# Performance work log

Hardware: AMD Instinct MI355X
Metric: run time of the kernel (lower is better)

The kernel has to match this reference:

```python
"""Hybrid streaming encoder trunk: one inference step, DEPTH=2 layers of parallel head groups.

Each layer: x <- x + W_out( concat[ A(h) * silu(gA), B(h) * silu(gB), C(h) * silu(gC) ] ),
where h = RMSNorm(x) and a single combined input projection W_in produces every
branch input (q/k/v/gates) as a partition of its output columns:
  A: chunk-band attention (own chunk + 8 previous chunks of CHUNK=64 frames) with a learned
     per-head bias indexed by clipped relative distance (no rotary; A has its own scheme)
  B: short gated conv  B * conv_w3( C * h_in ), depthwise width-3 causal convolution
  C: differential attention  (softmax(Q1K1) - lambda softmax(Q2K2)) V, per-head RMSNorm,
     scaled by (1 - lambda_init), partial rotary (theta 500000) on the first quarter of each
     q/k map's dims, block-causal chunk mask over the whole past
A final RMSNorm follows the last layer.

Inputs:
  x_prompt   (BATCH, SEQ, D_MODEL)         first frames of new streams, positions 0..SEQ-1
  x_sample   (DEC_BATCH, DEC_SEQ, D_MODEL) next frames of running streams, positions PAST_LEN..
  cache_a_k, cache_a_v (DEPTH, DEC_BATCH, A_WIN, A_HEADS, HEAD_DIM), A_WIN = min(8*CHUNK, PAST_LEN)
  state_conv (DEPTH, DEC_BATCH, CONV_WIDTH-1, B_WIDTH)   last conv input rows (C*h_in)
  cache_c_k  (DEPTH, DEC_BATCH, PAST_LEN, C_HEADS, 2, C_QK_DIM)   rotated keys of both maps
  cache_c_v  (DEPTH, DEC_BATCH, PAST_LEN, C_HEADS, C_V_DIM)
  weights: norm_g (DEPTH, D_MODEL), w_in (DEPTH, D_MODEL, D_IN_PROJ), w_out (DEPTH, D_MIX, D_MODEL),
    rel_bias (DEPTH, A_HEADS, 2*REL_CLIP+1), conv_w (DEPTH, CONV_WIDTH, B_WIDTH),
    lam_q1/lam_k1/lam_q2/lam_k2 (DEPTH, C_QK_DIM), subln_g (DEPTH, C_V_DIM), final_g (D_MODEL,)

Returns the tuple:
  y_prompt (BATCH, SEQ, D_MODEL), y_sample (DEC_BATCH, DEC_SEQ, D_MODEL),
  new_a_k_prompt, new_a_v_prompt (DEPTH, BATCH, min(8*CHUNK, SEQ), A_HEADS, HEAD_DIM),
  new_conv_prompt (DEPTH, BATCH, CONV_WIDTH-1, B_WIDTH),
  new_c_k_prompt (DEPTH, BATCH, SEQ, C_HEADS, 2, C_QK_DIM),
  new_c_v_prompt (DEPTH, BATCH, SEQ, C_HEADS, C_V_DIM),
  new_a_k_sample, new_a_v_sample (DEPTH, DEC_BATCH, DEC_SEQ, A_HEADS, HEAD_DIM),
  new_conv_sample (DEPTH, DEC_BATCH, CONV_WIDTH-1, B_WIDTH),
  new_c_k_sample (DEPTH, DEC_BATCH, DEC_SEQ, C_HEADS, 2, C_QK_DIM),
  new_c_v_sample (DEPTH, DEC_BATCH, DEC_SEQ, C_HEADS, C_V_DIM)
"""
import math
import jax
import jax.numpy as jnp
from jax import lax
import numpy as np

D_MODEL = 1024
BATCH = 1
SEQ = 16384
DEPTH = 2
DEC_BATCH = 16
DEC_SEQ = 16
PAST_LEN = 4096

CHUNK = 64
D_MIX = 1024
HEAD_DIM = 64
A_HEADS = 8
A_PREV_CHUNKS = 8
REL_CLIP = 128
B_WIDTH = 256
CONV_WIDTH = 3
C_HEADS = 4
C_QK_DIM = 32
C_V_DIM = 64
C_WIDTH = 256
ROPE_DIMS = 8
ROPE_THETA = 500000.0
Q_BLOCK = 128
NORM_EPS = 1e-6
SUBLN_EPS = 1e-5
SPLITS = (512, 512, 512, 512, 256, 256, 256, 256, 256, 256, 256, 256)
D_IN_PROJ = 4096


def rmsnorm(x, g, eps=NORM_EPS):
    xf = x.astype(jnp.float32)
    y = xf * lax.rsqrt(jnp.mean(xf * xf, axis=-1, keepdims=True) + eps)
    return (y * g.astype(jnp.float32)).astype(x.dtype)


def split_projection(h, w_in):
    z = jnp.einsum('bsd,de->bse', h, w_in)
    bounds = np.cumsum(np.array(SPLITS))[:-1].tolist()
    return jnp.split(z, bounds, axis=-1)


def partial_rope(x, pos):
    half = ROPE_DIMS // 2
    inv_freq = ROPE_THETA ** (-jnp.arange(half, dtype=jnp.float32) * (2.0 / ROPE_DIMS))
    ang = pos.astype(jnp.float32)[:, None] * inv_freq[None, :]
    cos = jnp.cos(ang)[:, None, None, :]
    sin = jnp.sin(ang)[:, None, None, :]
    xr = x[..., :ROPE_DIMS].astype(jnp.float32)
    x1, x2 = xr[..., :half], xr[..., half:]
    rot = jnp.concatenate([x1 * cos - x2 * sin, x2 * cos + x1 * sin], axis=-1).astype(x.dtype)
    return jnp.concatenate([rot, x[..., ROPE_DIMS:]], axis=-1)


def rel_bias_lookup(table, dist):
    idx = jnp.clip(dist, -REL_CLIP, REL_CLIP) + REL_CLIP
    return table.astype(jnp.float32)[:, idx]


def band_attention_prompt(q, k, v, rel_bias):
    B, S, H, Dh = q.shape
    nc = S // CHUNK
    band = (A_PREV_CHUNKS + 1) * CHUNK
    pad = ((0, 0), (A_PREV_CHUNKS * CHUNK, 0), (0, 0), (0, 0))
    kp = jnp.pad(k, pad).reshape(B, nc + A_PREV_CHUNKS, CHUNK, H, Dh)
    vp = jnp.pad(v, pad).reshape(B, nc + A_PREV_CHUNKS, CHUNK, H, Dh)
    kb = jnp.concatenate([kp[:, j:j + nc] for j in range(A_PREV_CHUNKS + 1)], axis=2)
    vb = jnp.concatenate([vp[:, j:j + nc] for j in range(A_PREV_CHUNKS + 1)], axis=2)
    qc = q.reshape(B, nc, CHUNK, H, Dh)
    s = jnp.einsum('bcqhd,bckhd->bchqk', qc, kb).astype(jnp.float32) * (Dh ** -0.5)
    r = jnp.arange(band)
    dist = jnp.arange(CHUNK)[:, None] + A_PREV_CHUNKS * CHUNK - r[None, :]
    s = s + rel_bias_lookup(rel_bias, dist)[None, None]
    key_pos = jnp.arange(nc)[:, None] * CHUNK - A_PREV_CHUNKS * CHUNK + r[None, :]
    s = jnp.where((key_pos >= 0)[None, :, None, None, :], s, -jnp.inf)
    p = jax.nn.softmax(s, axis=-1).astype(v.dtype)
    o = jnp.einsum('bchqk,bckhd->bcqhd', p, vb)
    return o.reshape(B, S, H * Dh)


def band_attention_sample(q, k, v, cache_k, cache_v, rel_bias):
    B, T, H, Dh = q.shape
    W = cache_k.shape[1]
    kk = jnp.concatenate([cache_k, k], axis=1)
    vv = jnp.concatenate([cache_v, v], axis=1)
    s = jnp.einsum('bqhd,bkhd->bhqk', q, kk).astype(jnp.float32) * (Dh ** -0.5)
    dist = jnp.arange(T)[:, None] + W - jnp.arange(W + T)[None, :]
    s = s + rel_bias_lookup(rel_bias, dist)[None]
    p = jax.nn.softmax(s, axis=-1).astype(v.dtype)
    o = jnp.einsum('bhqk,bkhd->bqhd', p, vv)
    return o.reshape(B, T, H * Dh)


def causal_conv(up, w, T):
    out = up[:, 0:T] * w[0]
    for j in range(1, CONV_WIDTH):
        out = out + up[:, j:j + T] * w[j]
    return out


def diff_lambda(lq1, lk1, lq2, lk2, lam_init):
    f = lambda a: a.astype(jnp.float32)
    return jnp.exp(jnp.sum(f(lq1) * f(lk1))) - jnp.exp(jnp.sum(f(lq2) * f(lk2))) + lam_init


def diff_combine(s, lam, v):
    p = jax.nn.softmax(s, axis=-1)
    a = p[:, :, 0] - lam * p[:, :, 1]
    return jnp.einsum('bhqk,bkhe->bqhe', a.astype(v.dtype), v)


def diff_attention_prompt(q, k, v, lam):
    B, S, H, _, d = q.shape
    nb = S // Q_BLOCK
    q_blocks = jnp.moveaxis(q.reshape(B, nb, Q_BLOCK, H, 2, d), 1, 0)
    key_chunk = jnp.arange(S) // CHUNK

    def one_block(args):
        qb, bi = args
        q_chunk = (bi * Q_BLOCK + jnp.arange(Q_BLOCK)) // CHUNK
        s = jnp.einsum('bqhmd,bkhmd->bhmqk', qb, k).astype(jnp.float32) * (d ** -0.5)
        s = jnp.where((key_chunk[None, :] <= q_chunk[:, None])[None, None, None], s, -jnp.inf)
        return diff_combine(s, lam, v)

    o = lax.map(one_block, (q_blocks, jnp.arange(nb)))
    return jnp.moveaxis(o, 0, 1).reshape(B, S, H, -1)


def diff_attention_sample(q, k, v, cache_k, cache_v, lam):
    d = q.shape[-1]
    kk = jnp.concatenate([cache_k, k], axis=1)
    vv = jnp.concatenate([cache_v, v], axis=1)
    s = jnp.einsum('bqhmd,bkhmd->bhmqk', q, kk).astype(jnp.float32) * (d ** -0.5)
    return diff_combine(s, lam, vv)


def merge_branches(o_a, a_g, o_b, b_g, o_c, c_g, w_out):
    y = jnp.concatenate([o_a * jax.nn.silu(a_g), o_b * jax.nn.silu(b_g), o_c * jax.nn.silu(c_g)], axis=-1)
    return jnp.einsum('bse,ed->bsd', y, w_out)


def prompt_layer(x, g, w_in, w_out, rel_bias, conv_w, subln_g, lam, lam_init):
    B, S, _ = x.shape
    h = rmsnorm(x, g)
    a_q, a_k, a_v, a_g, b_b, b_c, b_h, b_g, c_q, c_k, c_v, c_g = split_projection(h, w_in)
    k = a_k.reshape(B, S, A_HEADS, HEAD_DIM)
    v = a_v.reshape(B, S, A_HEADS, HEAD_DIM)
    o_a = band_attention_prompt(a_q.reshape(B, S, A_HEADS, HEAD_DIM), k, v, rel_bias)
    keep = min(A_PREV_CHUNKS * CHUNK, S)
    up = jnp.pad(b_c * b_h, ((0, 0), (CONV_WIDTH - 1, 0), (0, 0)))
    o_b = b_b * causal_conv(up, conv_w, S)
    pos = jnp.arange(S)
    cq = partial_rope(c_q.reshape(B, S, C_HEADS, 2, C_QK_DIM), pos)
    ck = partial_rope(c_k.reshape(B, S, C_HEADS, 2, C_QK_DIM), pos)
    cv = c_v.reshape(B, S, C_HEADS, C_V_DIM)
    o = diff_attention_prompt(cq, ck, cv, lam)
    o_c = (rmsnorm(o, subln_g, SUBLN_EPS) * (1.0 - lam_init)).reshape(B, S, C_WIDTH)
    y = x + merge_branches(o_a, a_g, o_b, b_g, o_c, c_g, w_out)
    return y, (k[:, S - keep:], v[:, S - keep:], up[:, -(CONV_WIDTH - 1):], ck, cv)


def sample_layer(x, ca_k, ca_v, c_conv, cc_k, cc_v, g, w_in, w_out, rel_bias, conv_w, subln_g, lam, lam_init):
    B, T, _ = x.shape
    past = cc_k.shape[1]
    h = rmsnorm(x, g)
    a_q, a_k, a_v, a_g, b_b, b_c, b_h, b_g, c_q, c_k, c_v, c_g = split_projection(h, w_in)
    k = a_k.reshape(B, T, A_HEADS, HEAD_DIM)
    v = a_v.reshape(B, T, A_HEADS, HEAD_DIM)
    o_a = band_attention_sample(a_q.reshape(B, T, A_HEADS, HEAD_DIM), k, v, ca_k, ca_v, rel_bias)
    up = jnp.concatenate([c_conv, b_c * b_h], axis=1)
    o_b = b_b * causal_conv(up, conv_w, T)
    pos = past + jnp.arange(T)
    cq = partial_rope(c_q.reshape(B, T, C_HEADS, 2, C_QK_DIM), pos)
    ck = partial_rope(c_k.reshape(B, T, C_HEADS, 2, C_QK_DIM), pos)
    cv = c_v.reshape(B, T, C_HEADS, C_V_DIM)
    o = diff_attention_sample(cq, ck, cv, cc_k, cc_v, lam)
    o_c = (rmsnorm(o, subln_g, SUBLN_EPS) * (1.0 - lam_init)).reshape(B, T, C_WIDTH)
    y = x + merge_branches(o_a, a_g, o_b, b_g, o_c, c_g, w_out)
    return y, (k, v, up[:, -(CONV_WIDTH - 1):], ck, cv)


def setup_inputs(seed: int = 0) -> dict:
    key = jax.random.key(seed)
    ks = jax.random.split(key, 20)
    a_win = min(A_PREV_CHUNKS * CHUNK, PAST_LEN)

    def nrm(k, shape, scale=1.0):
        return scale * jax.random.normal(k, shape, dtype=jnp.float32)

    return {
        'x_prompt': nrm(ks[0], (BATCH, SEQ, D_MODEL)),
        'x_sample': nrm(ks[1], (DEC_BATCH, DEC_SEQ, D_MODEL)),
        'cache_a_k': nrm(ks[2], (DEPTH, DEC_BATCH, a_win, A_HEADS, HEAD_DIM)),
        'cache_a_v': nrm(ks[3], (DEPTH, DEC_BATCH, a_win, A_HEADS, HEAD_DIM)),
        'state_conv': nrm(ks[4], (DEPTH, DEC_BATCH, CONV_WIDTH - 1, B_WIDTH)),
        'cache_c_k': nrm(ks[5], (DEPTH, DEC_BATCH, PAST_LEN, C_HEADS, 2, C_QK_DIM)),
        'cache_c_v': nrm(ks[6], (DEPTH, DEC_BATCH, PAST_LEN, C_HEADS, C_V_DIM)),
        'norm_g': 1.0 + nrm(ks[7], (DEPTH, D_MODEL), 0.05),
        'w_in': nrm(ks[8], (DEPTH, D_MODEL, D_IN_PROJ), D_MODEL ** -0.5),
        'w_out': nrm(ks[9], (DEPTH, D_MIX, D_MODEL), D_MIX ** -0.5),
        'rel_bias': nrm(ks[10], (DEPTH, A_HEADS, 2 * REL_CLIP + 1), 0.2),
        'conv_w': nrm(ks[11], (DEPTH, CONV_WIDTH, B_WIDTH), CONV_WIDTH ** -0.5),
        'lam_q1': nrm(ks[12], (DEPTH, C_QK_DIM), 0.1),
        'lam_k1': nrm(ks[13], (DEPTH, C_QK_DIM), 0.1),
        'lam_q2': nrm(ks[14], (DEPTH, C_QK_DIM), 0.1),
        'lam_k2': nrm(ks[15], (DEPTH, C_QK_DIM), 0.1),
        'subln_g': 1.0 + nrm(ks[16], (DEPTH, C_V_DIM), 0.05),
        'final_g': 1.0 + nrm(ks[17], (D_MODEL,), 0.05),
    }


def reference(x_prompt, x_sample, cache_a_k, cache_a_v, state_conv, cache_c_k, cache_c_v,
              norm_g, w_in, w_out, rel_bias, conv_w, lam_q1, lam_k1, lam_q2, lam_k2, subln_g, final_g):
    xp, xs = x_prompt, x_sample
    p_ak, p_av, p_conv, p_ck, p_cv = [], [], [], [], []
    s_ak, s_av, s_conv, s_ck, s_cv = [], [], [], [], []
    for l in range(DEPTH):
        lam_init = 0.8 - 0.6 * math.exp(-0.3 * l)
        lam = diff_lambda(lam_q1[l], lam_k1[l], lam_q2[l], lam_k2[l], lam_init)
        xp, (ak, av, cs, ck, cv) = prompt_layer(xp, norm_g[l], w_in[l], w_out[l], rel_bias[l],
                                                conv_w[l], subln_g[l], lam, lam_init)
        p_ak.append(ak); p_av.append(av); p_conv.append(cs); p_ck.append(ck); p_cv.append(cv)
        xs, (ak, av, cs, ck, cv) = sample_layer(xs, cache_a_k[l], cache_a_v[l], state_conv[l],
                                                cache_c_k[l], cache_c_v[l], norm_g[l], w_in[l], w_out[l],
                                                rel_bias[l], conv_w[l], subln_g[l], lam, lam_init)
        s_ak.append(ak); s_av.append(av); s_conv.append(cs); s_ck.append(ck); s_cv.append(cv)
    y_prompt = rmsnorm(xp, final_g)
    y_sample = rmsnorm(xs, final_g)
    return (y_prompt, y_sample,
            jnp.stack(p_ak), jnp.stack(p_av), jnp.stack(p_conv), jnp.stack(p_ck), jnp.stack(p_cv),
            jnp.stack(s_ak), jnp.stack(s_av), jnp.stack(s_conv), jnp.stack(s_ck), jnp.stack(s_cv))
```

## Files before the change

kernel.hip:

```cpp
#include <hip/hip_runtime.h>
#include <hip/hip_cooperative_groups.h>
#include <cstdio>
#include <cstdint>
namespace cg = cooperative_groups;
namespace pg8 {
#define PG8_LAS __attribute__((address_space(3)))
typedef unsigned short bf16_t;
typedef short bf16x8 __attribute__((ext_vector_type(8)));
typedef float f32x4 __attribute__((ext_vector_type(4)));
typedef unsigned u32x4 __attribute__((ext_vector_type(4)));
constexpr int BM = 256, BK = 64, HALF = 128, HTB = HALF * BK * 2  , STAGE_BYTES = 8 * HTB, NXCD = 8, WGM = 8;

__host__ __device__ __forceinline__ int lds_byte(int r, int c) { const int st = (r >> 4) * 2 + (c >> 5), rr = r & 15, cc = c & 31, ob = rr * 64 + cc * 2; return st * 1024 + (ob ^ (((ob >> 9) & 1) << 5)); }
__host__ __device__ __forceinline__ void stage_rc(int b, int& R, int& C) { const int st = b / 1024, sb = b % 1024, swz = sb ^ (((sb >> 9) & 1) << 5); R = (st >> 1) * 16 + swz / 64; C = (st & 1) * 32 + (swz % 64) / 2; }
__host__ __device__ __forceinline__ int perm32(int rho) { const int n = rho >> 4, i = rho & 15; return 8 * (i >> 2) + 4 * n + (i & 3); }

struct Unit { int pm, pn; };
struct Gemm { const bf16_t* A; const bf16_t* Bt; int M, N, K; };

struct StaticOrder {
    int nM, nN, nwg, G, c;
    __host__ __device__ void init(int M, int N, int G_, int c_) { nM = M / BM; nN = N / BM; nwg = nM * nN; G = G_; c = c_; }
    __host__ __device__ bool next(int i, Unit& u) const {
        const long L = (long)i * G + c; if (L >= nwg) return false;
        int wgid = (int)L; { const int q = nwg / NXCD, r = nwg % NXCD, xcd = wgid % NXCD, off = wgid / NXCD; wgid = (xcd < r ? xcd * (q + 1) : r * (q + 1) + (xcd - r) * q) + off; }
        const int nig = WGM * nN, gid = wgid / nig, fm = gid * WGM, gsz = (nM - fm) < WGM ? (nM - fm) : WGM;
        u.pm = fm + ((wgid % nig) % gsz); u.pn = (wgid % nig) / gsz; return true;
    }
    __device__ __forceinline__ void a_ready(const Unit&) const {}
    __device__ __forceinline__ void done(const Unit&) const {}
};
struct OneUnit {
    int pm, pn;
    __host__ __device__ bool next(int i, Unit& u) const { if (i) return false; u.pm = pm; u.pn = pn; return true; }
    __device__ __forceinline__ void a_ready(const Unit&) const {}
    __device__ __forceinline__ void done(const Unit&) const {}
};
__device__ __forceinline__ unsigned cvt_pk_bf16(float lo, float hi) { unsigned r; asm volatile("v_cvt_pk_bf16_f32 %0, %1, %2" : "=v"(r) : "v"(lo), "v"(hi)); return r; }
typedef float f32x2 __attribute__((ext_vector_type(2)));
constexpr float LOG2E = 1.4426950408889634f;
constexpr float SC_QA = 0.125f * LOG2E;
constexpr float SC_QC = 0.17677669529663687f * LOG2E;
constexpr int ZLD = 4096, MROWS = 16640, NPROMPT = 16384;
constexpr size_t WSO_MiB = 1u << 20;
constexpr size_t WSO_PANEL = 512 * 4  , WSO_CTL = 0, WSO_SSQ1 = 16384 * 4, WSO_SSQ2 = (16384 + 32768) * 4, WSO_SSQ0 = 1 * WSO_MiB, WSO_ROPE = 2 * WSO_MiB, WSO_WIN = 4 * WSO_MiB, WSO_WOUT = 20 * WSO_MiB, WSO_XB = 24 * WSO_MiB,
                 WSO_YMIX = 60 * WSO_MiB, WSO_X1 = 96 * WSO_MiB, WSO_Z = 164 * WSO_MiB, WSO_END = 296 * WSO_MiB;
constexpr size_t OO_Y = 0, OO_AKP = 17039360, OO_AVP = OO_AKP + 524288, OO_CONVP = OO_AVP + 524288, OO_CKP = OO_CONVP + 1024, OO_CVP = OO_CKP + 8388608,
                 OO_AKS = OO_CVP + 8388608, OO_AVS = OO_AKS + 262144, OO_CONVS = OO_AVS + 262144, OO_CKS = OO_CONVS + 16384, OO_CVS = OO_CKS + 131072, OO_END = OO_CVS + 131072;
__device__ __forceinline__ float silu_f(float x) { return x * __builtin_amdgcn_rcpf(1.0f + __builtin_amdgcn_exp2f(-x * LOG2E)); }
struct EpiIn {
    static constexpr bool PERM = true, AFTER_DRAIN = false;
    unsigned char* ws; float* out; int l;
    __device__ __forceinline__ void operator()(const f32x4 (&acc)[2][2][4][2], const Unit& u, int wr, int wc, int fr, int fq) const {
        const int pn = u.pn, pm = u.pm;
        bf16_t* Z = (bf16_t*)(ws + WSO_Z); const float* ssq = (const float*)(ws + (l == 0 ? WSO_SSQ0 : WSO_SSQ1)); const float* rope = (const float*)(ws + WSO_ROPE);
        float* o_ak_p = out + OO_AKP + (size_t)l * 262144; float* o_av_p = out + OO_AVP + (size_t)l * 262144; float* o_ak_s = out + OO_AKS + (size_t)l * 131072; float* o_av_s = out + OO_AVS + (size_t)l * 131072;
        float* o_ck_p = out + OO_CKP + (size_t)l * 4194304; float* o_cv_p = out + OO_CVP + (size_t)l * 4194304; float* o_ck_s = out + OO_CKS + (size_t)l * 65536; float* o_cv_s = out + OO_CVS + (size_t)l * 65536;
        const int rowl = wr * 64 + fr;
        const int colb = pn * BM + wc * 32 + 8 * fq;
        const bool rope_tile = (pn == 12 || pn == 13);
        const bool do_rope = rope_tile && fq == 0;
        const float sc = (pn < 2) ? SC_QA : (pn == 12 ? SC_QC : 1.f);
        const bool do_silu = (pn == 6 || pn == 7 || pn == 11 || pn == 15);
        float* ob = nullptr; int old = 0, ocol0 = 0;
        if (pn >= 2 && pn <= 5) { old = 512; ocol0 = (pn >= 4) ? 1024 : 512;
            if (pm == 64) ob = (pn >= 4) ? o_av_s : o_ak_s; else if (pm >= 62) ob = ((pn >= 4) ? o_av_p : o_ak_p) + (size_t)(pm - 62) * 256 * 512; }
        else if (pn == 13 || pn == 14) { old = 256; ocol0 = (pn == 13) ? 3328 : 3584;
            if (pm == 64) ob = (pn == 13) ? o_ck_s : o_cv_s; else ob = ((pn == 13) ? o_ck_p : o_cv_p) + (size_t)pm * 256 * 256; }
#pragma unroll
        for (int ai = 0; ai < 2; ++ai)
#pragma unroll
            for (int m = 0; m < 4; ++m) {
                const int rl = rowl + ai * HALF + m * 16, row = pm * BM + rl;
                const float rs = __builtin_amdgcn_rsqf(ssq[row] * (1.0f / 1024.0f) + 1e-6f);
                f32x4 rc = {1.f, 1.f, 1.f, 1.f}, rsn = {0.f, 0.f, 0.f, 0.f};
                if (do_rope) { rc = *(const f32x4*)(rope + (size_t)row * 8); rsn = *(const f32x4*)(rope + (size_t)row * 8 + 4); }
#pragma unroll
                for (int bj = 0; bj < 2; ++bj) {
                    f32x4 v0 = acc[ai][bj][m][0] * rs, v1 = acc[ai][bj][m][1] * rs;
                    const int col = colb + bj * HALF;
                    if (rope_tile) { const f32x4 a = v0 * rc - v1 * rsn, b = v1 * rc + v0 * rsn; v0 = a; v1 = b; }
                    if (ob) { float* op = ob + (size_t)rl * old + (col - ocol0); *(f32x4*)op = v0; *(f32x4*)(op + 4) = v1; }
                    if (do_silu) { v0 = (f32x4){silu_f(v0[0]), silu_f(v0[1]), silu_f(v0[2]), silu_f(v0[3])}; v1 = (f32x4){silu_f(v1[0]), silu_f(v1[1]), silu_f(v1[2]), silu_f(v1[3])}; }
                    v0 = v0 * sc; v1 = v1 * sc;
                    u32x4 w; w.x = cvt_pk_bf16(v0[0], v0[1]); w.y = cvt_pk_bf16(v0[2], v0[3]); w.z = cvt_pk_bf16(v1[0], v1[1]); w.w = cvt_pk_bf16(v1[2], v1[3]);
                    *(u32x4*)(Z + (size_t)row * ZLD + col) = w;
                }
                asm volatile("" ::: "memory");
            }
    }
};
struct EpiOut {
    static constexpr bool PERM = true, AFTER_DRAIN = false;
    unsigned char* ws; const float* x_p; const float* x_s; int l; const float* fg; float* yout;
    __device__ __forceinline__ void operator()(f32x4 (&acc)[2][2][4][2], const Unit& u, int wr, int wc, int fr, int fq) const {
        const int pm = u.pm; const int colb = u.pn * BM + wc * 32 + 8 * fq;
        float* X1 = (float*)(ws + WSO_X1) + (size_t)pm * BM * 1024; bf16_t* XB = (bf16_t*)(ws + WSO_XB) + (size_t)pm * BM * 1024; float* ssq = (float*)(ws + (l == 0 ? WSO_SSQ1 : WSO_SSQ2)) + pm * BM;
        const float* res = (l == 0) ? ((pm == 64) ? x_s : x_p + (size_t)pm * BM * 1024) : X1;
        const unsigned off0 = (unsigned)(wr * 64 + fr) * 1024u + (unsigned)colb;
        const bool fuse = (l == 1 && pm < 64);
#pragma unroll
        for (int ai = 0; ai < 2; ++ai)
#pragma unroll
            for (int m = 0; m < 4; ++m) {
                const unsigned offr = off0 + (unsigned)(ai * HALF + m * 16) * 1024u; float q = 0.f;
#pragma unroll
                for (int bj = 0; bj < 2; ++bj) { const unsigned off = offr + bj * HALF;
                    const f32x4 v0 = acc[ai][bj][m][0] + *(const f32x4*)(res + off), v1 = acc[ai][bj][m][1] + *(const f32x4*)(res + off + 4);
                    if (fuse) { acc[ai][bj][m][0] = v0; acc[ai][bj][m][1] = v1; }
                    else {
                        *(f32x4*)(X1 + off) = v0; *(f32x4*)(X1 + off + 4) = v1;
                        u32x4 w; w.x = cvt_pk_bf16(v0[0], v0[1]); w.y = cvt_pk_bf16(v0[2], v0[3]); w.z = cvt_pk_bf16(v1[0], v1[1]); w.w = cvt_pk_bf16(v1[2], v1[3]);
                        *(u32x4*)(XB + off) = w; }
                    q += (v0[0] * v0[0] + v0[1] * v0[1]) + (v0[2] * v0[2] + v0[3] * v0[3]) + (v1[0] * v1[0] + v1[1] * v1[1]) + (v1[2] * v1[2] + v1[3] * v1[3]);
                    asm volatile("" ::: "memory"); }
                q += __shfl_xor(q, 16); q += __shfl_xor(q, 32);
                if (fq == 0) atomicAdd(ssq + (wr * 64 + fr + ai * HALF + m * 16), q);
                asm volatile("" ::: "memory");
            }
        if (fuse) {
            unsigned* cnt = (unsigned*)(ws + WSO_PANEL) + 64 * pm;
            asm volatile("s_waitcnt vmcnt(0)" ::: "memory");
            if (__builtin_amdgcn_readfirstlane(fr + 16 * fq) == (fr + 16 * fq)) __hip_atomic_fetch_add(cnt, 1u, __ATOMIC_RELAXED, __HIP_MEMORY_SCOPE_AGENT);
            unsigned spins = 0;
            while (__hip_atomic_load(cnt, __ATOMIC_RELAXED, __HIP_MEMORY_SCOPE_AGENT) < 32u) { __builtin_amdgcn_s_sleep(2); if (++spins > (1u << 22)) break; }
            float* yo = yout + (size_t)pm * BM * 1024;
#pragma unroll
            for (int ai = 0; ai < 2; ++ai)
#pragma unroll
                for (int m = 0; m < 4; ++m) {
                    const int rl = wr * 64 + fr + ai * HALF + m * 16;
                    const float sq = __hip_atomic_load(ssq + rl, __ATOMIC_RELAXED, __HIP_MEMORY_SCOPE_AGENT);
                    const float rs = __builtin_amdgcn_rsqf(sq * (1.0f / 1024.0f) + 1e-6f);
                    const unsigned offr = off0 + (unsigned)(ai * HALF + m * 16) * 1024u;
#pragma unroll
                    for (int bj = 0; bj < 2; ++bj) {
                        const f32x4 g0 = *(const f32x4*)(fg + colb + bj * HALF), g1 = *(const f32x4*)(fg + colb + bj * HALF + 4);
                        *(f32x4*)(yo + offr + bj * HALF) = acc[ai][bj][m][0] * rs * g0; *(f32x4*)(yo + offr + bj * HALF + 4) = acc[ai][bj][m][1] * rs * g1;
                        asm volatile("" ::: "memory"); }
                }
        }
    }
};
template <class Epi, class Sched, bool ALIGN_EPI = false, bool SP2 = false>
__device__ __forceinline__ void gemm_phase(PG8_LAS unsigned char* lds, const Gemm g, const Sched& S, const Epi& E) {
    int tid_ = threadIdx.x; asm volatile("" : "+v"(tid_));
    const int tid = tid_, wid = __builtin_amdgcn_readfirstlane(tid >> 6), lane = tid & 63, wr = wid >> 2, wc = wid & 3, fr = lane & 15, fq = lane >> 4;
    const int K = g.K, nt = K / BK;
    unsigned voffA[2], voffB[2];
#pragma unroll
    for (int i = 0; i < 2; ++i) { int R, C; stage_rc(tid * 16 + i * 8192, R, C); const int Rb = Epi::PERM ? ((R & ~31) + perm32(R & 31)) : R;
        voffA[i] = (unsigned)(R * K + C) * 2u; voffB[i] = (unsigned)(Rb * K + C) * 2u; }
    const size_t kstep = (size_t)(BK * 2);
    const size_t hstep = (size_t)HALF * K * 2;
    const size_t tstep = 2 * hstep;
    const unsigned ldsw = (unsigned)wid * 1024u;
    const int aoff = lds_byte(wr * 64 + fr, fq * 8), boff = lds_byte(wc * 32 + fr, fq * 8);
#define PG8_SA(b, h) (((b) * 2 + (h)) * HTB)
#define PG8_SB(b, h) ((4 + (b) * 2 + (h)) * HTB)
#define PG8_STAGE(bufoff, gbase, voff) do { _Pragma("unroll") for (int _i = 0; _i < 2; ++_i) \
        __builtin_amdgcn_global_load_lds((const unsigned*)((const char*)(gbase) + (voff)[_i]), (PG8_LAS unsigned*)(lds + (bufoff) + ldsw + _i * 8192), 16, 0, 0); } while (0)
#define PG8_LDA(dst, b, h) do { _Pragma("unroll") for (int m = 0; m < 4; ++m) _Pragma("unroll") for (int k = 0; k < 2; ++k) dst[m][k] = *(const PG8_LAS bf16x8*)(lds + PG8_SA(b, h) + aoff + m * 2048 + k * 1024); } while (0)
#define PG8_LDB(dst, b, h) do { _Pragma("unroll") for (int n = 0; n < 2; ++n) _Pragma("unroll") for (int k = 0; k < 2; ++k) dst[n][k] = *(const PG8_LAS bf16x8*)(lds + PG8_SB(b, h) + boff + n * 2048 + k * 1024); } while (0)
#define PG8_MMA(ai, bj, At, Bt) do { __builtin_amdgcn_s_setprio(1); _Pragma("unroll") for (int m = 0; m < 4; ++m) _Pragma("unroll") for (int n = 0; n < 2; ++n) _Pragma("unroll") for (int k = 0; k < 2; ++k) \
        acc[ai][bj][m][n] = __builtin_amdgcn_mfma_f32_16x16x32_bf16(Bt[n][k], At[m][k], acc[ai][bj][m][n], 0, 0, 0); __builtin_amdgcn_s_setprio(0); } while (0)
#define PG8_WAIT_V(n) asm volatile("s_waitcnt vmcnt(" #n ")" ::: "memory")
#define PG8_WAIT_L(n) asm volatile("s_waitcnt lgkmcnt(" #n ")" ::: "memory")
#define PG8_BAR __builtin_amdgcn_s_barrier()
#define PG8_SCHED __builtin_amdgcn_sched_barrier(0)
    Unit cur, nxt; int ui = 0;
    if (!S.next(0, cur)) return;
    f32x4 acc[2][2][4][2];
#pragma unroll
    for (int a = 0; a < 2; ++a)
#pragma unroll
        for (int b = 0; b < 2; ++b)
#pragma unroll
            for (int m = 0; m < 4; ++m)
#pragma unroll
                for (int n = 0; n < 2; ++n) acc[a][b][m][n] = (f32x4){0.f, 0.f, 0.f, 0.f};
    bf16x8 At[4][2], B0[2][2], B1[2][2];
    const char* cA = (const char*)g.A + (size_t)cur.pm * tstep; const char* cB = (const char*)g.Bt + (size_t)cur.pn * tstep;
    S.a_ready(cur);
    if constexpr (SP2) {
        PG8_STAGE(PG8_SB(0, 0), cB, voffB); PG8_STAGE(PG8_SB(0, 1), cB + hstep, voffB); PG8_STAGE(PG8_SA(0, 0), cA, voffA); PG8_STAGE(PG8_SA(0, 1), cA + hstep, voffA);
        if (wr == 1) PG8_BAR;
        PG8_WAIT_V(2); PG8_BAR;
        PG8_STAGE(PG8_SB(1, 0), cB + kstep, voffB); PG8_STAGE(PG8_SA(1, 0), cA + kstep, voffA); PG8_STAGE(PG8_SB(1, 1), cB + hstep + kstep, voffB);
        PG8_WAIT_V(6); PG8_BAR;
    } else {
        PG8_STAGE(PG8_SB(0, 0), cB, voffB); PG8_STAGE(PG8_SA(0, 0), cA, voffA); PG8_STAGE(PG8_SB(0, 1), cB + hstep, voffB); PG8_STAGE(PG8_SA(0, 1), cA + hstep, voffA);
        if (wr == 1) PG8_BAR;
        PG8_WAIT_V(4); PG8_BAR;
        PG8_STAGE(PG8_SB(1, 0), cB + kstep, voffB); PG8_STAGE(PG8_SA(1, 0), cA + kstep, voffA); PG8_STAGE(PG8_SB(1, 1), cB + hstep + kstep, voffB);
        PG8_WAIT_V(6); PG8_BAR;
    }
    for (;;) {
        const bool has_next = S.next(ui + 1, nxt);
        const char* nA = has_next ? (const char*)g.A + (size_t)nxt.pm * tstep : cA; const char* nB = has_next ? (const char*)g.Bt + (size_t)nxt.pn * tstep : cB;
        for (int t = 0; t < nt; t += 2) {
            const bool last = (t == nt - 2);
            const char* a1 = cA + (size_t)(t + 1) * kstep;
            const char* a2 = last ? nA : cA + (size_t)(t + 2) * kstep; const char* b2 = last ? nB : cB + (size_t)(t + 2) * kstep;
            const char* a3 = a2 + kstep; const char* b3 = b2 + kstep;
            if (last && has_next) S.a_ready(nxt);
            if constexpr (SP2) {
            PG8_LDB(B0, 0, 0); PG8_LDB(B1, 0, 1); PG8_SCHED; PG8_LDA(At, 0, 0); PG8_STAGE(PG8_SA(1, 1), a1 + hstep, voffA);
            PG8_WAIT_V(8); PG8_WAIT_L(0); PG8_BAR; PG8_MMA(0, 0, At, B0); PG8_MMA(0, 1, At, B1); PG8_BAR; PG8_SCHED;
            PG8_LDA(At, 0, 1); PG8_STAGE(PG8_SB(0, 0), b2, voffB); PG8_STAGE(PG8_SB(0, 1), b2 + hstep, voffB); PG8_STAGE(PG8_SA(0, 0), a2, voffA);
            PG8_WAIT_V(8); PG8_WAIT_L(0); PG8_BAR; PG8_MMA(1, 0, At, B0); PG8_MMA(1, 1, At, B1); PG8_BAR; PG8_SCHED;
            PG8_LDB(B0, 1, 0); PG8_LDB(B1, 1, 1); PG8_SCHED; PG8_LDA(At, 1, 0); PG8_STAGE(PG8_SA(0, 1), a2 + hstep, voffA);
            PG8_WAIT_V(8); PG8_WAIT_L(0); PG8_BAR; PG8_MMA(0, 0, At, B0); PG8_MMA(0, 1, At, B1); PG8_BAR; PG8_SCHED;
            PG8_LDA(At, 1, 1); PG8_STAGE(PG8_SB(1, 0), b3, voffB); PG8_STAGE(PG8_SB(1, 1), b3 + hstep, voffB); PG8_STAGE(PG8_SA(1, 0), a3, voffA);
            PG8_WAIT_V(8); PG8_WAIT_L(0); PG8_BAR; PG8_MMA(1, 0, At, B0); PG8_MMA(1, 1, At, B1); PG8_BAR; PG8_SCHED;
            } else {
            PG8_LDB(B0, 0, 0); PG8_SCHED; PG8_LDA(At, 0, 0); PG8_STAGE(PG8_SA(1, 1), a1 + hstep, voffA);
            PG8_WAIT_L(8); PG8_BAR; PG8_WAIT_L(0); PG8_MMA(0, 0, At, B0); PG8_BAR; PG8_SCHED;
            PG8_LDB(B1, 0, 1); PG8_STAGE(PG8_SB(0, 0), b2, voffB);
            PG8_BAR; PG8_WAIT_L(0); PG8_MMA(0, 1, At, B1); PG8_BAR;
            PG8_LDA(At, 0, 1); PG8_STAGE(PG8_SA(0, 0), a2, voffA);
            PG8_BAR; PG8_WAIT_L(0); PG8_MMA(1, 0, At, B0); PG8_BAR; PG8_SCHED;
            PG8_STAGE(PG8_SB(0, 1), b2 + hstep, voffB);
            PG8_WAIT_V(6); PG8_BAR; PG8_MMA(1, 1, At, B1); PG8_BAR;
            PG8_LDB(B0, 1, 0); PG8_SCHED; PG8_LDA(At, 1, 0); PG8_STAGE(PG8_SA(0, 1), a2 + hstep, voffA);
            PG8_WAIT_L(8); PG8_BAR; PG8_WAIT_L(0); PG8_MMA(0, 0, At, B0); PG8_BAR; PG8_SCHED;
            PG8_LDB(B1, 1, 1); PG8_STAGE(PG8_SB(1, 0), b3, voffB);
            PG8_BAR; PG8_WAIT_L(0); PG8_MMA(0, 1, At, B1); PG8_BAR;
            PG8_LDA(At, 1, 1); PG8_STAGE(PG8_SA(1, 0), a3, voffA);
            PG8_BAR; PG8_WAIT_L(0); PG8_MMA(1, 0, At, B0); PG8_BAR; PG8_SCHED;
            PG8_STAGE(PG8_SB(1, 1), b3 + hstep, voffB);
            PG8_WAIT_V(6); PG8_BAR; PG8_MMA(1, 1, At, B1); PG8_BAR;
            }
        }
        if constexpr (ALIGN_EPI) { if (wr == 0) PG8_BAR; }
        if constexpr (!Epi::AFTER_DRAIN) { E(acc, cur, wr, wc, fr, fq); S.done(cur); }
        if (!has_next) break;
#pragma unroll
        for (int a = 0; a < 2; ++a)
#pragma unroll
            for (int b = 0; b < 2; ++b)
#pragma unroll
                for (int m = 0; m < 4; ++m)
#pragma unroll
                    for (int n = 0; n < 2; ++n) acc[a][b][m][n] = (f32x4){0.f, 0.f, 0.f, 0.f};
        cur = nxt; cA = nA; cB = nB; ++ui;
        if constexpr (ALIGN_EPI) { if (wr == 1) PG8_BAR; }
    }
    PG8_WAIT_V(0);
    if constexpr (!ALIGN_EPI) { if (wr == 0) PG8_BAR; }
    PG8_BAR;
    if constexpr (Epi::AFTER_DRAIN) { E.fused(acc, cur, wr, wc, fr, fq, lds, wid, lane); S.done(cur); }
#undef PG8_SA
#undef PG8_SB
#undef PG8_STAGE
#undef PG8_LDA
#undef PG8_LDB
#undef PG8_MMA
#undef PG8_WAIT_V
#undef PG8_WAIT_L
#undef PG8_BAR
#undef PG8_SCHED
}
}
#define LAS __attribute__((address_space(3)))
typedef unsigned short bf16_t;
typedef LAS unsigned char* ldsp;
typedef short bf16x8 __attribute__((ext_vector_type(8)));
typedef short s16x4 __attribute__((ext_vector_type(4)));
typedef float f32x16 __attribute__((ext_vector_type(16)));
typedef float f32x4 __attribute__((ext_vector_type(4)));
typedef float f32x2 __attribute__((ext_vector_type(2)));
typedef unsigned u32x4 __attribute__((ext_vector_type(4)));
typedef unsigned u32x2 __attribute__((ext_vector_type(2)));
typedef __bf16 bf16x2_t __attribute__((ext_vector_type(2)));
using pg8::ZLD; using pg8::MROWS; using pg8::NPROMPT; using pg8::LOG2E;
__device__ __forceinline__ int crow(int r, int hi) { return (r & 3) + 8 * (r >> 2) + 4 * hi; }
__device__ __forceinline__ unsigned cvtpk(float lo, float hi) { f32x2 v = {lo, hi}; bf16x2_t b = __builtin_convertvector(v, bf16x2_t); return __builtin_bit_cast(unsigned, b); }
__device__ __forceinline__ float bf_lo(unsigned w) { return __uint_as_float(w << 16); }
__device__ __forceinline__ float bf_hi(unsigned w) { return __uint_as_float(w & 0xffff0000u); }
__device__ __forceinline__ float xhalf_max(float m) { auto rr = __builtin_amdgcn_permlane32_swap(__float_as_uint(m), __float_as_uint(m), false, false); return fmaxf(__uint_as_float(rr[0]), __uint_as_float(rr[1])); }
__device__ __forceinline__ float xhalf_sum(float m) { auto rr = __builtin_amdgcn_permlane32_swap(__float_as_uint(m), __float_as_uint(m), false, false); return __uint_as_float(rr[0]) + __uint_as_float(rr[1]); }
__device__ __forceinline__ s16x4 vtr(ldsp p) { typedef short v4i16_t __attribute__((ext_vector_type(4))); return __builtin_bit_cast(s16x4, __builtin_amdgcn_ds_read_tr16_b64_v4i16((LAS v4i16_t*)p)); }
__device__ __forceinline__ float max3f(float a, float b, float c) { float r; asm("v_max3_f32 %0, %1, %2, %3" : "=v"(r) : "v"(a), "v"(b), "v"(c)); return r; }
__device__ __forceinline__ float max2f(float a, float b) { float r; asm("v_max_f32_e32 %0, %1, %2" : "=v"(r) : "v"(a), "v"(b)); return r; }
__device__ __forceinline__ float sum8_s(float acc, float a, float b, float c, float d, float e, float f, float g, float h) {
    asm("s_nop 0\n\tv_add_f32_e32 %0, %0, %1\n\tv_add_f32_e32 %0, %0, %2\n\tv_add_f32_e32 %0, %0, %3\n\tv_add_f32_e32 %0, %0, %4\n\tv_add_f32_e32 %0, %0, %5\n\tv_add_f32_e32 %0, %0, %6\n\tv_add_f32_e32 %0, %0, %7\n\tv_add_f32_e32 %0, %0, %8"
        : "+v"(acc) : "v"(a), "v"(b), "v"(c), "v"(d), "v"(e), "v"(f), "v"(g), "v"(h));
    return acc; }
__device__ __forceinline__ float sum4_s(float acc, float a, float b, float c, float d) {
    asm("s_nop 0\n\tv_add_f32_e32 %0, %0, %1\n\tv_add_f32_e32 %0, %0, %2\n\tv_add_f32_e32 %0, %0, %3\n\tv_add_f32_e32 %0, %0, %4" : "+v"(acc) : "v"(a), "v"(b), "v"(c), "v"(d));
    return acc; }
__device__ __forceinline__ float fadd_s(float a, float b) { float r; asm("v_add_f32_e32 %0, %1, %2" : "=v"(r) : "v"(a), "v"(b)); return r; }
#define MFMA32(a, b, c) __builtin_amdgcn_mfma_f32_32x32x16_bf16((a), (b), (c), 0, 0, 0)

constexpr int KPITCH = 144, KT_BYTES = 64 * KPITCH, VT_BYTES = 8192, TILE_BYTES = KT_BYTES + VT_BYTES, BUF_BYTES = 2 * TILE_BYTES;
constexpr int COMB_OFF = 2 * BUF_BYTES, COMB_WAVE = 17408, TAB_OFF = COMB_OFF + 4 * COMB_WAVE, TAB_N = 640, TAB_DDMAX = 576, MISC_OFF = TAB_OFF + TAB_N * 4 + 16, LDS_BYTES = 147456;
static_assert(MISC_OFF + 64 <= LDS_BYTES, "LDS map");
constexpr float NEG_BIG = -1.0e30f, THR = 8.0f;
#ifndef REDO_LIMIT
#define REDO_LIMIT 256.0f
#endif
struct AU {
    const bf16_t* q; int nq; int nt, ntc; const float* kc; const float* vc; int cp; const bf16_t* kz; const bf16_t* vz; int lastv; int nqg;
    int tlo0, thi0, tlo1, thi1; int qpos0, kpos0; const bf16_t* gate; bf16_t* y; const float* tabsrc;
};
#ifndef ATTN_INL
#define ATTN_INL __forceinline__
#endif
template <int MODE  >
__device__ ATTN_INL void attn_unit(const AU& d, ldsp lds, float lam, int lsel, const float* subg) {
    constexpr bool WIDE = (MODE == 2), BIAS = (MODE != 0);
    constexpr int NMAP = (MODE == 1) ? 1 : 2, NSTEP = (MODE == 0) ? 2 : 4, NSUB = WIDE ? 2 : 1;
#define KC(MP) ((MODE == 0) ? (MP) * 32 : 0)
    int tid_ = threadIdx.x; asm volatile("" : "+v"(tid_));
    const int tid = tid_, lane = tid & 63, wid = __builtin_amdgcn_readfirstlane(tid >> 6), qg = WIDE ? wid : (wid & 3), ks = WIDE ? 0 : (wid >> 2), r32 = lane & 31, hi = lane >> 5;
    int tlo = (qg >> 1) ? d.tlo1 : d.tlo0; int thi = (qg >> 1) ? d.thi1 : d.thi0; if (qg >= d.nqg) thi = -1;
    if (WIDE) { thi = d.tlo0 + wid; tlo = max(thi - 8, 0); }
    const int qoff0 = WIDE ? 64 * wid : 32 * qg;
    const LAS float* tab = (const LAS float*)(lds + TAB_OFF);
    float tabv0 = 0.f, tabv1 = 0.f;
    if (BIAS) { tabv0 = d.tabsrc[min(max(TAB_DDMAX - tid, -128), 128) + 128]; if (tid + 512 < TAB_N) tabv1 = d.tabsrc[min(max(TAB_DDMAX - (tid + 512), -128), 128) + 128]; }
    bf16x8 qf[NMAP][NSTEP];
    const ldsp Qw = lds + COMB_OFF + wid * 8192;
    if (WIDE) {
        u32x4 qv_[8];
#pragma unroll
        for (int j = 0; j < 8; ++j) qv_[j] = *(const u32x4*)(d.q + (size_t)(qoff0 + lane) * ZLD + j * 8);
#pragma unroll
        for (int j = 0; j < 8; ++j) *(LAS u32x4*)(Qw + lane * 128 + ((j ^ (lane & 7)) * 16)) = qv_[j];
    }
#define QFRAG(MP, ST) (WIDE ? *(const LAS bf16x8*)(Qw + (32 * (MP) + r32) * 128 + ((((ST) * 2 + hi) ^ (r32 & 7)) * 16)) : qf[MP][ST])
#pragma unroll
    for (int mp = 0; mp < (WIDE ? 0 : NMAP); ++mp) { int qrow = qoff0 + r32; if (qrow >= d.nq) qrow = d.nq - 1;
      const bf16_t* qp = d.q + (size_t)qrow * ZLD;
#pragma unroll
      for (int st = 0; st < NSTEP; ++st) qf[mp][st] = *(const bf16x8*)(qp + KC(mp) + st * 16 + hi * 8); }
    f32x16 O[NMAP][2]; float mref[NMAP], lsum[NMAP];
#pragma unroll
    for (int mp = 0; mp < NMAP; ++mp) { mref[mp] = 0.f; lsum[mp] = 0.f;
#pragma unroll
        for (int db = 0; db < 2; ++db)
#pragma unroll
            for (int i = 0; i < 16; ++i) O[mp][db][i] = 0.f; }
    const int lrow = tid >> 3, lch = tid & 7;
    const int kwoff = lrow * KPITCH + lch * 16, vwoff = (lch >> 2) * 4096 + lrow * 64 + (lch & 3) * 16;
    const int kroff = r32 * KPITCH + hi * 16;
    const int vroff = (4 * hi + ((lane & 15) >> 2)) * 64 + ((lane >> 4) & 1) * 32 + (lane & 3) * 8;
    u32x4 stK[2], stV[2];
    const int nit = (d.nt + 1) >> 1; bool started = false;
#define AT_ISSUE(IT) do { if (!WIDE) _Pragma("unroll") for (int i_ = 0; i_ < 2; ++i_) { const int t_ = 2 * (IT) + i_; if (t_ < d.nt && t_ >= d.ntc) { int r_ = lrow; if (t_ == d.nt - 1 && r_ >= d.lastv) r_ = d.lastv - 1; \
        const size_t off_ = ((size_t)(t_ - d.ntc) * 64 + r_) * ZLD + lch * 8; stK[i_] = *(const u32x4*)(d.kz + off_); stV[i_] = *(const u32x4*)(d.vz + off_); } } } while (0)
#define AT_WRITE(IT, BUF) do { _Pragma("unroll") for (int i_ = 0; i_ < 2; ++i_) { const int t_ = 2 * (IT) + i_; if (t_ < d.nt) { u32x4 kk_, vv_; if (WIDE) { const size_t off_ = ((size_t)t_ * 64 + lrow) * ZLD + lch * 8; kk_ = *(const u32x4*)(d.kz + off_); vv_ = *(const u32x4*)(d.vz + off_); } else if (t_ >= d.ntc) { kk_ = stK[i_]; vv_ = stV[i_]; } else { \
        const size_t off_ = ((size_t)t_ * 64 + lrow) * d.cp + lch * 8; const f32x4 a_ = *(const f32x4*)(d.kc + off_), b_ = *(const f32x4*)(d.kc + off_ + 4), c_ = *(const f32x4*)(d.vc + off_), e_ = *(const f32x4*)(d.vc + off_ + 4); \
        kk_ = (u32x4){cvtpk(a_[0], a_[1]), cvtpk(a_[2], a_[3]), cvtpk(b_[0], b_[1]), cvtpk(b_[2], b_[3])}; vv_ = (u32x4){cvtpk(c_[0], c_[1]), cvtpk(c_[2], c_[3]), cvtpk(e_[0], e_[1]), cvtpk(e_[2], e_[3])}; } \
        *(LAS u32x4*)((BUF) + i_ * TILE_BYTES + kwoff) = kk_; *(LAS u32x4*)((BUF) + i_ * TILE_BYTES + KT_BYTES + vwoff) = vv_; } } } while (0)
    unsigned pf_dummy = 0;
    const int pf_tile = tid >> 8, pf_v = (tid >> 7) & 1, pf_row = (tid >> 1) & 63, pf_line = tid & 1;
#define AT_TOUCH(IT) do { const int t_ = 2 * (IT) + pf_tile; if (t_ < d.ntc) { const float* p_ = (pf_v ? d.vc : d.kc) + ((size_t)t_ * 64 + pf_row) * d.cp + pf_line * 32; \
        asm volatile("global_load_dword %0, %1, off" : "=v"(pf_dummy) : "v"(p_) : "memory"); } } while (0)
    if (d.ntc > 0) { AT_TOUCH(1); AT_TOUCH(2); }
    AT_ISSUE(0);
    if (BIAS) { ((LAS float*)(lds + TAB_OFF))[tid] = tabv0 * LOG2E; if (tid + 512 < TAB_N) ((LAS float*)(lds + TAB_OFF))[tid + 512] = tabv1 * LOG2E; }
    for (int it = 0; it < nit; ++it) {
        const ldsp buf = lds + (it & 1) * BUF_BYTES;
        AT_WRITE(it, buf);
        __builtin_amdgcn_s_waitcnt(0); asm volatile("" : "+v"(pf_dummy));
        __syncthreads();
#pragma nounroll
        for (int sub = 0; sub < NSUB; ++sub) {
        const int t = 2 * it + (WIDE ? sub : ks);
        const bool vis = (t >= tlo && t <= thi);
        const ldsp Kt = buf + (WIDE ? sub : ks) * TILE_BYTES, Vt = Kt + KT_BYTES;
        bf16x8 kf0[2 * NSTEP];
        if (vis) {
#pragma unroll
            for (int st = 0; st < (WIDE ? 2 : NSTEP); ++st) { kf0[2 * st] = *(const LAS bf16x8*)(Kt + kroff + (st * 16) * 2); kf0[2 * st + 1] = *(const LAS bf16x8*)(Kt + kroff + 32 * KPITCH + (st * 16) * 2); }
        }
        __builtin_amdgcn_sched_barrier(0);
        if (sub == 0 && it + 1 < nit) AT_ISSUE(it + 1);
        if (sub == 0 && d.ntc > 0) AT_TOUCH(it + 3);
        __builtin_amdgcn_sched_barrier(0);
        if (vis) {
            const int valid = (t == d.nt - 1) ? d.lastv : 64;
            f32x16 S0[NMAP], S1[NMAP];
#define AT_BIAS(MP) do { const int qb_ = d.qpos0 + qoff0 + (WIDE ? 32 * (MP) : 0), kp0_ = d.kpos0 + 64 * t; \
                if (qb_ - (kp0_ + 63) >= 128) { const float c_ = tab[TAB_DDMAX - 128]; _Pragma("unroll") for (int i = 0; i < 16; ++i) { S0[MP][i] += c_; S1[MP][i] += c_; } } \
                else { int j0_ = TAB_DDMAX - (qb_ + r32 - kp0_ - 4 * hi); asm volatile("" : "+v"(j0_)); const LAS float* tb_ = tab + j0_; \
                    _Pragma("unroll") for (int i = 0; i < 16; ++i) { S0[MP][i] += tb_[(i & 3) + 8 * (i >> 2)]; S1[MP][i] += tb_[(i & 3) + 8 * (i >> 2) + 32]; } } } while (0)
#define AT_QK(MP) do { f32x16 negm_; _Pragma("unroll") for (int i = 0; i < 16; ++i) negm_[i] = -mref[MP]; \
                _Pragma("unroll") for (int st = 0; st < NSTEP; ++st) { \
                    const bf16x8 a0_ = *(const LAS bf16x8*)(Kt + kroff + (KC(MP) + st * 16) * 2); \
                    const bf16x8 a1_ = *(const LAS bf16x8*)(Kt + kroff + 32 * KPITCH + (KC(MP) + st * 16) * 2); \
                    if (st == 0) { S0[MP] = MFMA32(a0_, QFRAG(MP, st), negm_); S1[MP] = MFMA32(a1_, QFRAG(MP, st), negm_); } \
                    else { S0[MP] = MFMA32(a0_, QFRAG(MP, st), S0[MP]); S1[MP] = MFMA32(a1_, QFRAG(MP, st), S1[MP]); } } \
                if (BIAS) AT_BIAS(MP); \
                if (0) { const int qpos = d.qpos0 + 32 * qg + r32, kp0 = d.kpos0 + 64 * t; \
                    if (d.qpos0 + 32 * qg - (kp0 + 63) >= 128) { const float c = tab[256]; _Pragma("unroll") for (int i = 0; i < 16; ++i) { S0[MP][i] += c; S1[MP][i] += c; } } \
                    else { _Pragma("unroll") for (int i = 0; i < 16; ++i) { int dd = qpos - (kp0 + crow(i, hi)); int d0 = min(max(dd, -128), 128), d1 = min(max(dd - 32, -128), 128); S0[MP][i] += tab[d0 + 128]; S1[MP][i] += tab[d1 + 128]; } } } \
                if (valid < 64) { _Pragma("unroll") for (int i = 0; i < 16; ++i) { const int k = crow(i, hi); if (k >= valid) S0[MP][i] = NEG_BIG; if (k + 32 >= valid) S1[MP][i] = NEG_BIG; } } } while (0)
#define AT_SLOW(MP) do { asm volatile("s_nop 15\n\ts_nop 7" : "+v"(S0[MP]), "+v"(S1[MP])); \
                float ra_ = max3f(S0[MP][0], S0[MP][1], S1[MP][0]), rb_ = max3f(S0[MP][2], S0[MP][3], S1[MP][1]); ra_ = max3f(ra_, S1[MP][2], S1[MP][3]); \
                _Pragma("unroll") for (int i = 4; i < 16; i += 4) { ra_ = max3f(ra_, S0[MP][i], S0[MP][i + 1]); rb_ = max3f(rb_, S0[MP][i + 2], S0[MP][i + 3]); ra_ = max3f(ra_, S1[MP][i], S1[MP][i + 1]); rb_ = max3f(rb_, S1[MP][i + 2], S1[MP][i + 3]); } \
                const float rm_ = xhalf_max(max2f(ra_, rb_)); \
                const float dl_ = started ? fmaxf(rm_, 0.f) : rm_, al_ = started ? __builtin_amdgcn_exp2f(-dl_) : 1.f; \
                mref[MP] += dl_; lsum[MP] *= al_; \
                _Pragma("unroll") for (int i = 0; i < 16; ++i) { S0[MP][i] -= dl_; S1[MP][i] -= dl_; } \
                _Pragma("unroll") for (int db = 0; db < 2; ++db) _Pragma("unroll") for (int i = 0; i < 16; ++i) O[MP][db][i] *= al_; } while (0)
#define AT_EXPSUM(MP) do { sa = 0.f; sb = 0.f; \
                _Pragma("unroll") for (int i = 0; i < 16; ++i) { S0[MP][i] = __builtin_amdgcn_exp2f(S0[MP][i]); S1[MP][i] = __builtin_amdgcn_exp2f(S1[MP][i]); } \
                _Pragma("unroll") for (int i = 0; i < 16; i += 8) { sa = sum8_s(sa, S0[MP][i], S0[MP][i + 1], S0[MP][i + 2], S0[MP][i + 3], S0[MP][i + 4], S0[MP][i + 5], S0[MP][i + 6], S0[MP][i + 7]); \
                    sb = sum8_s(sb, S1[MP][i], S1[MP][i + 1], S1[MP][i + 2], S1[MP][i + 3], S1[MP][i + 4], S1[MP][i + 5], S1[MP][i + 6], S1[MP][i + 7]); } } while (0)
#define AT_CVT(MP) do { _Pragma("unroll") for (int s_ = 0; s_ < 2; ++s_) { \
                u32x4 w0_ = {cvtpk(S0[MP][8 * s_], S0[MP][8 * s_ + 1]), cvtpk(S0[MP][8 * s_ + 2], S0[MP][8 * s_ + 3]), cvtpk(S0[MP][8 * s_ + 4], S0[MP][8 * s_ + 5]), cvtpk(S0[MP][8 * s_ + 6], S0[MP][8 * s_ + 7])}; \
                u32x4 w1_ = {cvtpk(S1[MP][8 * s_], S1[MP][8 * s_ + 1]), cvtpk(S1[MP][8 * s_ + 2], S1[MP][8 * s_ + 3]), cvtpk(S1[MP][8 * s_ + 4], S1[MP][8 * s_ + 5]), cvtpk(S1[MP][8 * s_ + 6], S1[MP][8 * s_ + 7])}; \
                Pf[s_] = __builtin_bit_cast(bf16x8, w0_); Pf[2 + s_] = __builtin_bit_cast(bf16x8, w1_); } } while (0)
#define AT_VF(J) ({ const s16x4 lo_ = vfr[2 * (J)], hh_ = vfr[2 * (J) + 1]; (bf16x8){lo_[0], lo_[1], lo_[2], lo_[3], hh_[0], hh_[1], hh_[2], hh_[3]}; })
#define AT_VLOAD() do { _Pragma("unroll") for (int j_ = 0; j_ < 8; ++j_) { vfr[2 * j_] = vtr(Vt + vroff + (j_ & 1) * 4096 + (j_ >> 1) * 1024); vfr[2 * j_ + 1] = vtr(Vt + vroff + (j_ & 1) * 4096 + (j_ >> 1) * 1024 + 512); } } while (0)
#define SBAR() __builtin_amdgcn_sched_barrier(0)
            float sa, sb; bf16x8 Pf[4]; s16x4 vfr[16];
            { f32x16 negm_;
#pragma unroll
              for (int i = 0; i < 16; ++i) negm_[i] = -mref[0];
#pragma unroll
              for (int st = 0; st < NSTEP; ++st) {
                  const bf16x8 q_ = QFRAG(0, st);
                  const bf16x8 ka_ = (WIDE && st >= 2) ? *(const LAS bf16x8*)(Kt + kroff + (st * 16) * 2) : kf0[2 * st], kb_ = (WIDE && st >= 2) ? *(const LAS bf16x8*)(Kt + kroff + 32 * KPITCH + (st * 16) * 2) : kf0[2 * st + 1];
                  if (st == 0) { S0[0] = MFMA32(ka_, q_, negm_); S1[0] = MFMA32(kb_, q_, negm_); }
                  else { S0[0] = MFMA32(ka_, q_, S0[0]); S1[0] = MFMA32(kb_, q_, S1[0]); } }
              if (BIAS) AT_BIAS(0);
              if (0) { const int qpos = d.qpos0 + 32 * qg + r32, kp0 = d.kpos0 + 64 * t;
                  if (d.qpos0 + 32 * qg - (kp0 + 63) >= 128) { const float c = tab[256];
#pragma unroll
                      for (int i = 0; i < 16; ++i) { S0[0][i] += c; S1[0][i] += c; } }
                  else {
#pragma unroll
                      for (int i = 0; i < 16; ++i) { int dd = qpos - (kp0 + crow(i, hi)); int d0 = min(max(dd, -128), 128), d1 = min(max(dd - 32, -128), 128); S0[0][i] += tab[d0 + 128]; S1[0][i] += tab[d1 + 128]; } } }
              if (valid < 64) {
#pragma unroll
                  for (int i = 0; i < 16; ++i) { const int k = crow(i, hi); if (k >= valid) S0[0][i] = NEG_BIG; if (k + 32 >= valid) S1[0][i] = NEG_BIG; } } }
            if (!started) AT_SLOW(0);
            if (NMAP == 2) {
                constexpr int M1 = NMAP - 1;
                bf16x8 kf1[4]; f32x16 negm1; bf16x8 wka = kf1[0], wkb = kf1[0];
                bf16x8 wq = wka;
                if (WIDE) { wka = *(const LAS bf16x8*)(Kt + kroff); wkb = *(const LAS bf16x8*)(Kt + kroff + 32 * KPITCH); wq = QFRAG(M1, 0); }
                if (!WIDE) {
#pragma unroll
                for (int st = 0; st < 2; ++st) { kf1[2 * st] = *(const LAS bf16x8*)(Kt + kroff + (32 + st * 16) * 2); kf1[2 * st + 1] = *(const LAS bf16x8*)(Kt + kroff + 32 * KPITCH + (32 + st * 16) * 2); } }
#pragma unroll
                for (int i = 0; i < 16; ++i) negm1[i] = -mref[M1];
                sa = 0.f; sb = 0.f;
                SBAR();
#pragma unroll
                for (int g = 0; g < 4; ++g) {
                    if (WIDE) {
                        bf16x8 na_ = wka, nb_ = wkb;
                        if (g < 3) { na_ = *(const LAS bf16x8*)(Kt + kroff + ((g + 1) * 16) * 2); nb_ = *(const LAS bf16x8*)(Kt + kroff + 32 * KPITCH + ((g + 1) * 16) * 2); }
                        bf16x8 nq_ = wq;
                        if (g < 3) nq_ = QFRAG(M1, (g + 1) % NSTEP);
                        if (g == 0) { S0[M1] = MFMA32(wka, wq, negm1); S1[M1] = MFMA32(wkb, wq, negm1); }
                        else { S0[M1] = MFMA32(wka, wq, S0[M1]); S1[M1] = MFMA32(wkb, wq, S1[M1]); }
                        wka = na_; wkb = nb_; wq = nq_;
                    } else {
                    if (g == 0) S0[M1] = MFMA32(kf1[0], qf[M1][0], negm1); else if (g == 1) S1[M1] = MFMA32(kf1[1], qf[M1][0], negm1);
                    else if (g == 2) S0[M1] = MFMA32(kf1[2], qf[M1][1], S0[M1]); else S1[M1] = MFMA32(kf1[3], qf[M1][1], S1[M1]); }
                    SBAR();
#pragma unroll
                    for (int i = 4 * g; i < 4 * g + 4; ++i) { S0[0][i] = __builtin_amdgcn_exp2f(S0[0][i]); S1[0][i] = __builtin_amdgcn_exp2f(S1[0][i]); }
                    if (g & 1) sb = sum8_s(sb, S0[0][4 * g], S0[0][4 * g + 1], S0[0][4 * g + 2], S0[0][4 * g + 3], S1[0][4 * g], S1[0][4 * g + 1], S1[0][4 * g + 2], S1[0][4 * g + 3]);
                    else sa = sum8_s(sa, S0[0][4 * g], S0[0][4 * g + 1], S0[0][4 * g + 2], S0[0][4 * g + 3], S1[0][4 * g], S1[0][4 * g + 1], S1[0][4 * g + 2], S1[0][4 * g + 3]);
                    SBAR();
                }
                if (WIDE) AT_BIAS(M1);
                if (valid < 64) {
#pragma unroll
                    for (int i = 0; i < 16; ++i) { const int k = crow(i, hi); if (k >= valid) S0[M1][i] = NEG_BIG; if (k + 32 >= valid) S1[M1][i] = NEG_BIG; } }
            } else AT_EXPSUM(0);
            if (started && __any(!(sa + sb <= REDO_LIMIT))) { AT_QK(0); AT_SLOW(0); AT_EXPSUM(0); }
            lsum[0] += sa + sb;
            AT_VLOAD();
            AT_CVT(0);
            if (NMAP == 2) {
                constexpr int M1 = NMAP - 1;
                if (!started) AT_SLOW(M1);
                sa = 0.f; sb = 0.f;
                SBAR();
#pragma unroll
                for (int j = 0; j < 8; ++j) {
                    O[0][j & 1] = MFMA32(AT_VF(j), Pf[j >> 1], O[0][j & 1]);
                    SBAR();
                    S0[M1][2 * j] = __builtin_amdgcn_exp2f(S0[M1][2 * j]); S0[M1][2 * j + 1] = __builtin_amdgcn_exp2f(S0[M1][2 * j + 1]);
                    S1[M1][2 * j] = __builtin_amdgcn_exp2f(S1[M1][2 * j]); S1[M1][2 * j + 1] = __builtin_amdgcn_exp2f(S1[M1][2 * j + 1]);
                    if (j & 1) sb = sum4_s(sb, S0[M1][2 * j], S0[M1][2 * j + 1], S1[M1][2 * j], S1[M1][2 * j + 1]); else sa = sum4_s(sa, S0[M1][2 * j], S0[M1][2 * j + 1], S1[M1][2 * j], S1[M1][2 * j + 1]);
                    SBAR();
                }
                if (started && __any(!(sa + sb <= REDO_LIMIT))) { AT_QK(M1); AT_SLOW(M1); AT_EXPSUM(M1); }
                lsum[M1] += sa + sb;
#pragma unroll
                for (int k = 0; k < 4; ++k) {
                    const f32x16& sx = (k < 2) ? S0[M1] : S1[M1]; const int b = 8 * (k & 1);
                    const u32x4 w_ = {cvtpk(sx[b], sx[b + 1]), cvtpk(sx[b + 2], sx[b + 3]), cvtpk(sx[b + 4], sx[b + 5]), cvtpk(sx[b + 6], sx[b + 7])};
                    Pf[k] = __builtin_bit_cast(bf16x8, w_);
                    SBAR();
                    O[M1][0] = MFMA32(AT_VF(2 * k), Pf[k], O[M1][0]); O[M1][1] = MFMA32(AT_VF(2 * k + 1), Pf[k], O[M1][1]);
                    SBAR();
                }
            } else {
#pragma unroll
                for (int j = 0; j < 8; ++j) O[0][j & 1] = MFMA32(AT_VF(j), Pf[j >> 1], O[0][j & 1]);
            }
#undef AT_SLOW
#undef AT_EXPSUM
#undef AT_CVT
#undef AT_VF
#undef AT_VLOAD
#undef SBAR
#undef AT_BIAS
            started = true;
#undef AT_QK
        }
        }
    }
#undef AT_ISSUE
#undef AT_TOUCH
#undef AT_WRITE
    __syncthreads();
    if (!started) {
#pragma unroll
        for (int mp = 0; mp < NMAP; ++mp) mref[mp] = NEG_BIG;
    }
    u32x2 gpre[8];
    if (MODE == 1 && ks == 0 && qg < d.nqg) { const int row_ = min(32 * qg + r32, d.nq - 1);
#pragma unroll
        for (int j = 0; j < 8; ++j) gpre[j] = *(const u32x2*)(d.gate + (size_t)row_ * ZLD + 32 * (j >> 2) + 8 * (j & 3) + 4 * hi); }
    const ldsp cw = lds + COMB_OFF + qg * COMB_WAVE;
    if (!WIDE && ks == 1 && qg < d.nqg) {
#pragma unroll
        for (int mp = 0; mp < NMAP; ++mp) {
#pragma unroll
            for (int db = 0; db < 2; ++db)
#pragma unroll
                for (int i = 0; i < 16; ++i) *(LAS float*)(cw + ((mp * 2 + db) * 16 + i) * 256 + lane * 4) = O[mp][db][i];
            *(LAS float*)(cw + 16384 + (mp * 2) * 256 + lane * 4) = mref[mp]; *(LAS float*)(cw + 16384 + (mp * 2 + 1) * 256 + lane * 4) = lsum[mp];
        }
    }
    __syncthreads();
    if (WIDE) {
#pragma unroll
        for (int mp = 0; mp < NMAP; ++mp) {
            const float fin = 1.0f / xhalf_sum(lsum[mp]); const int row = qoff0 + 32 * mp + r32;
#pragma unroll
            for (int db = 0; db < 2; ++db)
#pragma unroll
                for (int g4 = 0; g4 < 4; ++g4) {
                    const int d0 = 32 * db + 8 * g4 + 4 * hi;
                    const u32x2 gw = *(const u32x2*)(d.gate + (size_t)row * ZLD + d0);
                    const float y0 = O[mp][db][4 * g4] * fin * bf_lo(gw.x), y1 = O[mp][db][4 * g4 + 1] * fin * bf_hi(gw.x), y2 = O[mp][db][4 * g4 + 2] * fin * bf_lo(gw.y), y3 = O[mp][db][4 * g4 + 3] * fin * bf_hi(gw.y);
                    *(u32x2*)(d.y + (size_t)row * 1024 + d0) = (u32x2){cvtpk(y0, y1), cvtpk(y2, y3)};
                }
        }
    } else
    if (ks == 0 && qg < d.nqg) {
        float linv[NMAP];
#pragma unroll
        for (int mp = 0; mp < NMAP; ++mp) {
            const float mb = *(const LAS float*)(cw + 16384 + (mp * 2) * 256 + lane * 4), lb = *(const LAS float*)(cw + 16384 + (mp * 2 + 1) * 256 + lane * 4);
            const float mt = fmaxf(mref[mp], mb), aa = __builtin_amdgcn_exp2f(mref[mp] - mt), ab = __builtin_amdgcn_exp2f(mb - mt);
            const float l = xhalf_sum(lsum[mp] * aa + lb * ab);
            linv[mp] = 1.0f / l;
#pragma unroll
            for (int db = 0; db < 2; ++db)
#pragma unroll
                for (int i = 0; i < 16; ++i) O[mp][db][i] = O[mp][db][i] * aa + *(const LAS float*)(cw + ((mp * 2 + db) * 16 + i) * 256 + lane * 4) * ab;
        }
        float fin = 1.f;
        if (MODE == 0) {
            const float i1 = linv[0], i2 = lam * linv[NMAP - 1]; float ss = 0.f;
#pragma unroll
            for (int db = 0; db < 2; ++db)
#pragma unroll
                for (int i = 0; i < 16; ++i) { const float o = O[0][db][i] * i1 - O[NMAP - 1][db][i] * i2; O[0][db][i] = o; ss += o * o; }
            ss = xhalf_sum(ss);
            int sel_ = lsel; asm volatile("" : "+s"(sel_));
            fin = __builtin_amdgcn_rsqf(ss * (1.0f / 64.0f) + 1e-5f) * ((sel_ == 0) ? 0.8f : 0.6444909324090307f);
        } else fin = linv[0];
        const int row = 32 * qg + r32;
        if (row < d.nq) {
#pragma unroll
            for (int db = 0; db < 2; ++db)
#pragma unroll
                for (int g4 = 0; g4 < 4; ++g4) {
                    const int d0 = 32 * db + 8 * g4 + 4 * hi;
                    const u32x2 gw = (MODE == 1) ? gpre[db * 4 + g4] : *(const u32x2*)(d.gate + (size_t)row * ZLD + d0);
                    f32x4 sg = {1.f, 1.f, 1.f, 1.f}; if (MODE == 0) sg = *(const f32x4*)(subg + d0);
                    const float y0 = O[0][db][4 * g4] * fin * sg[0] * bf_lo(gw.x), y1 = O[0][db][4 * g4 + 1] * fin * sg[1] * bf_hi(gw.x);
                    const float y2 = O[0][db][4 * g4 + 2] * fin * sg[2] * bf_lo(gw.y), y3 = O[0][db][4 * g4 + 3] * fin * sg[3] * bf_hi(gw.y);
                    *(u32x2*)(d.y + (size_t)row * 1024 + d0) = (u32x2){cvtpk(y0, y1), cvtpk(y2, y3)};
                }
        }
    }
}
#undef KC
#undef QFRAG
using namespace pg8;
#ifndef P1_ALIGN
#define P1_ALIGN true
#endif
constexpr size_t WS_CTL = WSO_CTL, CTL_BYTES = 1u << 20, WS_SSQ0 = WSO_SSQ0, WS_ROPE = WSO_ROPE, WS_WIN = WSO_WIN, WS_WOUT = WSO_WOUT, WS_XB = WSO_XB, WS_YMIX = WSO_YMIX, WS_X1 = WSO_X1, WS_Z = WSO_Z, WS_END = WSO_END;
static_assert((size_t)MROWS * 1024 * 2 <= 36u * (1u << 20) && (size_t)MROWS * 1024 * 4 <= 68u * (1u << 20) && (size_t)MROWS * 4096 * 2 <= 132u * (1u << 20), "ws map");
constexpr int CTL_Q0 = 0, CTL_SI = 64, CTL_SM = 128, CTL_SSQ1 = 16384, CTL_SSQ2 = 16384 + 32768;
static_assert((CTL_SSQ2 + MROWS) * 4 <= (int)CTL_BYTES, "ctl");
constexpr size_t O_Y = OO_Y, O_CONVP = OO_CONVP, O_CONVS = OO_CONVS, O_END = OO_END;
struct Args { const float* in[18]; float* out; unsigned char* ws; };

__device__ __forceinline__ float wave_sum(float v) {
#pragma unroll
    for (int o = 1; o < 64; o <<= 1) v += __shfl_xor(v, o);
    return v;
}
__device__ __forceinline__ unsigned f2bf(float f) { unsigned u = __builtin_bit_cast(unsigned, f); return (u + 0x7fffu + ((u >> 16) & 1u)) >> 16; }
__device__ __forceinline__ unsigned pk2(float lo, float hi) { return f2bf(lo) | (f2bf(hi) << 16); }
__device__ __forceinline__ void p0_transpose_item(const float* W, const float* g, int K, int N, bf16_t* WT, LAS float* scr, int item, int lane) {
    const int nblk = N / 32, kb = item / nblk, nb = item % nblk, k0 = 64 * kb, n0 = 32 * nb;
#pragma unroll 8
    for (int i = 0; i < 32; ++i) { const int kk = 2 * i + (lane >> 5); const float gs = g ? g[k0 + kk] : 1.f; scr[kk * 33 + (lane & 31)] = W[(size_t)(k0 + kk) * N + n0 + (lane & 31)] * gs; }
    asm volatile("s_waitcnt lgkmcnt(0)" ::: "memory");
    const int c = lane & 7;
#pragma unroll
    for (int j = 0; j < 4; ++j) { const int n = (lane >> 3) + 8 * j; const LAS float* s = scr + (8 * c) * 33 + n;
        u32x4 o; o.x = pk2(s[0 * 33], s[1 * 33]); o.y = pk2(s[2 * 33], s[3 * 33]); o.z = pk2(s[4 * 33], s[5 * 33]); o.w = pk2(s[6 * 33], s[7 * 33]);
        *(u32x4*)(WT + (size_t)(n0 + n) * K + k0 + 8 * c) = o; }
    asm volatile("s_waitcnt lgkmcnt(0)" ::: "memory");
}

#define XB_TMO      128
#define XB_XCNT(j)  (256  + 64 * (j))
#define XB_XSUB(j)  (1280 + 64 * (j))
#define XB_XGEN(j)  (2304 + 64 * (j))
#define XB_TOP      3328
#define XB_TOPGEN   3392
#define XCD_BAR_WORDS 3456
#define XB_SPIN_CAP (1u << 18)

__device__ __forceinline__ unsigned xb_ld(unsigned* p)              { return __hip_atomic_load(p, __ATOMIC_RELAXED, __HIP_MEMORY_SCOPE_AGENT); }
__device__ __forceinline__ unsigned xb_add(unsigned* p, unsigned v) { return __hip_atomic_fetch_add(p, v, __ATOMIC_RELAXED, __HIP_MEMORY_SCOPE_AGENT); }
__device__ __forceinline__ unsigned xb_xcc_id() { return (unsigned)__builtin_amdgcn_s_getreg((3 << 11) | 20) & 0xFu; }
#define XB_SPIN(cond, bar) do { unsigned _sp = 0; while (cond) { __builtin_amdgcn_s_sleep(1); \
    if ((++_sp & 255u) == 0u) { if (xb_ld(&(bar)[XB_TMO])) break; if (_sp > XB_SPIN_CAP) { atomicAdd(&(bar)[XB_TMO], 1u); break; } } } } while (0)

struct XcdBarrier {
    unsigned* bar; unsigned x;
    volatile LAS unsigned* st;
};

__device__ __forceinline__ XcdBarrier xcd_barrier_post(unsigned* bar, volatile LAS unsigned* st) {
    XcdBarrier b; b.bar = bar; b.x = xb_xcc_id(); b.st = st;
    if (threadIdx.x == 0) (void)xb_add(&bar[XB_XCNT(b.x)], 1u);
    return b;
}
__device__ __forceinline__ void xcd_barrier_complete(unsigned* bar, unsigned x, unsigned& nloc, unsigned& nx) {
    const unsigned G = gridDim.x * gridDim.y * gridDim.z;
    unsigned sum, cnt, mine, sp = 0u;
    for (;;) {
        sum = 0u; cnt = 0u; mine = 0u;
#pragma unroll
        for (unsigned j = 0; j < 16; ++j) { const unsigned c = xb_ld(&bar[XB_XCNT(j)]); sum += c; cnt += (c > 0u) ? 1u : 0u; mine = (j == x) ? c : mine; }
        if (sum == G) break;
        __builtin_amdgcn_s_sleep(1);
        if ((++sp & 255u) == 0u) { if (xb_ld(&bar[XB_TMO])) break; if (sp > XB_SPIN_CAP) { atomicAdd(&bar[XB_TMO], 1u); break; } }
    }
    nloc = mine > 0u ? mine : 1u; nx = cnt > 0u ? cnt : 1u;
}

__device__ __forceinline__ void xcd_barrier(const XcdBarrier& b) {
    asm volatile("s_waitcnt vmcnt(0)" ::: "memory");
    __syncthreads();
    if (threadIdx.x == 0) {
        unsigned* bar = b.bar;
        __builtin_amdgcn_s_waitcnt(0);
        unsigned nloc = b.st[0], nx = b.st[1];
        if (nloc == 0u) { xcd_barrier_complete(bar, b.x, nloc, nx); b.st[0] = nloc; b.st[1] = nx; }
        const unsigned old = xb_add(&bar[XB_XSUB(b.x)], 1u);
        const unsigned gen = old / nloc;
        if (old + 1u == (gen + 1u) * nloc) {
            __builtin_amdgcn_fence(__ATOMIC_RELEASE, "agent");
            asm volatile("s_waitcnt vmcnt(0)" ::: "memory");
            const unsigned og = xb_add(&bar[XB_TOP], 1u);
            const unsigned tg = og / nx;
            if (og + 1u == (tg + 1u) * nx) xb_add(&bar[XB_TOPGEN], 1u);
            else XB_SPIN(xb_ld(&bar[XB_TOPGEN]) == tg, bar);
            __builtin_amdgcn_fence(__ATOMIC_ACQUIRE, "agent");
            xb_add(&bar[XB_XGEN(b.x)], 1u);
            asm volatile("s_waitcnt vmcnt(0)" ::: "memory");
        } else {
            XB_SPIN(xb_ld(&bar[XB_XGEN(b.x)]) == gen, bar);
            __builtin_amdgcn_fence(__ATOMIC_ACQUIRE, "agent");
            asm volatile("s_waitcnt vmcnt(0)" ::: "memory");
        }
    }
    __syncthreads();
}

constexpr int CTL_XBAR = 8192;
static_assert(CTL_XBAR + XCD_BAR_WORDS <= CTL_SSQ1, "ctl map");

__global__ void __launch_bounds__(512) fwd_megakernel(Args args) {
    extern __shared__ __attribute__((aligned(16))) unsigned char lds_raw[];
    cg::grid_group grid = cg::this_grid();
    const ldsp lds = (ldsp)lds_raw;
    const int tid = threadIdx.x, lane = tid & 63, wave = __builtin_amdgcn_readfirstlane(tid >> 6);
    const int G = gridDim.x, bx = blockIdx.x;
    unsigned char* ws = args.ws; float* out = args.out;
    unsigned* ctl = (unsigned*)(ws + WS_CTL);
    float* SSQ0 = (float*)(ws + WS_SSQ0); float* SSQ1 = (float*)ctl + CTL_SSQ1; float* SSQ2 = (float*)ctl + CTL_SSQ2;
    float* ROPE = (float*)(ws + WS_ROPE);
    bf16_t* WIN = (bf16_t*)(ws + WS_WIN); bf16_t* WOUT = (bf16_t*)(ws + WS_WOUT);
    bf16_t* XB = (bf16_t*)(ws + WS_XB); bf16_t* YMIX = (bf16_t*)(ws + WS_YMIX); float* X1 = (float*)(ws + WS_X1); bf16_t* Z = (bf16_t*)(ws + WS_Z);
    const float* x_p = args.in[0]; const float* x_s = args.in[1];
    volatile LAS unsigned* xb_st = (volatile LAS unsigned*)(lds + MISC_OFF + 16);
    if (tid < 2) xb_st[tid] = 0u;
    __syncthreads();
    const XcdBarrier xbar = xcd_barrier_post(ctl + CTL_XBAR, xb_st);

    {
        LAS float* scr = (LAS float*)(lds + wave * 16384);
        const int gw = bx * 8 + wave, NGW = G * 8;
        constexpr int I_IN = (1024 / 64) * (4096 / 32), I_OUT = (1024 / 64) * (1024 / 32), NITEMS = 2 * I_IN + 2 * I_OUT;
        for (int it = gw; it < NITEMS; it += NGW) {
            int r = it;
            if (r < 2 * I_IN) { const int l = r / I_IN; r -= l * I_IN; p0_transpose_item(args.in[8] + (size_t)l * 1024 * 4096, args.in[7] + l * 1024, 1024, 4096, WIN + (size_t)l * 4096 * 1024, scr, r, lane); }
            else { r -= 2 * I_IN; const int l = r / I_OUT; r -= l * I_OUT; p0_transpose_item(args.in[9] + (size_t)l * 1024 * 1024, nullptr, 1024, 1024, WOUT + (size_t)l * 1024 * 1024, scr, r, lane); }
        }
        for (int m = gw; m < MROWS; m += NGW) {
            const float* xr = (m < NPROMPT) ? x_p + (size_t)m * 1024 : x_s + (size_t)(m - NPROMPT) * 1024;
            f32x4 v[4]; float s = 0.f;
#pragma unroll
            for (int j = 0; j < 4; ++j) { v[j] = *((const f32x4*)xr + lane + 64 * j); s += (v[j][0] * v[j][0] + v[j][1] * v[j][1]) + (v[j][2] * v[j][2] + v[j][3] * v[j][3]); }
            s = wave_sum(s);
            if (lane == 0) SSQ0[m] = s;
#pragma unroll
            for (int j = 0; j < 4; ++j) *((u32x2*)(XB + (size_t)m * 1024) + lane + 64 * j) = (u32x2){cvtpk(v[j][0], v[j][1]), cvtpk(v[j][2], v[j][3])};
        }
        for (int e = bx * 512 + tid; e < MROWS * 4; e += G * 512) {
            const int row = e >> 2, i = e & 3; const int pos = (row < NPROMPT) ? row : 4096 + ((row - NPROMPT) & 15);
            const float invf = (i == 0) ? 1.0f : (i == 1 ? 0.037606030930863934f : (i == 2 ? 0.0014142135623730950f : 5.318295896944988e-05f));
            const float ang = (float)pos * invf;
            const double rev = (double)ang * 0.15915494309189535; const float fr = (float)(rev - __builtin_rint(rev));
            ROPE[(size_t)row * 8 + i] = __builtin_amdgcn_cosf(fr); ROPE[(size_t)row * 8 + 4 + i] = __builtin_amdgcn_sinf(fr);
        }
    }
    xcd_barrier(xbar);
    if (gridDim.x > 65535u) grid.sync();
#ifdef PROBE_SYNCX
    for (int i_ = 0; i_ < PROBE_SYNCX; ++i_) grid.sync();
#endif

    for (int l = 0; l < 2; ++l) {
        {
            pg8::Gemm g{XB, WIN + (size_t)l * 4096 * 1024, NPROMPT, 4096, 1024}; pg8::StaticOrder S; S.init(NPROMPT, 4096, G, bx);
            pg8::EpiIn E{ws, out, l};

#ifndef NO_GEMM1
            pg8::gemm_phase<pg8::EpiIn, pg8::StaticOrder, P1_ALIGN, true>(lds, g, S, E);
#ifdef PROBE_P1X
            if (l == 0) { grid.sync(); pg8::gemm_phase<pg8::EpiIn, pg8::StaticOrder, true, true>(lds, g, S, E); }
#endif
#endif

        }
        xcd_barrier(xbar);
        {
            const float lam_init = (l == 0) ? 0.2f : 0.35550906759096927f;
            float d1 = 0.f, d2 = 0.f;
            for (int i = 0; i < 32; ++i) { d1 += args.in[12][l * 32 + i] * args.in[13][l * 32 + i]; d2 += args.in[14][l * 32 + i] * args.in[15][l * 32 + i]; }
            const float lam = __int_as_float(__builtin_amdgcn_readfirstlane(__float_as_int(__expf(d1) - __expf(d2) + lam_init))), dummy_oml_ = 0.f; const int oml = l;
            const float* subg = args.in[16] + l * 64;
            volatile LAS int* misc = (volatile LAS int*)(lds + MISC_OFF);
            constexpr int N_SI = 16, N_PC = 512, N_SC = 64, N_PA = 1024, N_SA = 128, N_CV = 130, N_SO = 4, N_TOT = N_SI + N_PC + N_SC + N_PA + N_SA + N_CV + N_SO;
            constexpr unsigned N_SMIX = N_SC + N_SA + 2;
#ifndef PROBE_P2X
#define PROBE_P2X 1
#endif
            for (int rep = 0; rep < ((l == 0) ? PROBE_P2X : 1); ++rep) {
            if (rep > 0) grid.sync();
            for (;;) {
                __syncthreads();
                if (tid == 0) misc[0] = (int)atomicAdd(ctl + CTL_Q0 + l + 2 * rep, 1u);
                __syncthreads();
                int ui = misc[0]; ui = __builtin_amdgcn_readfirstlane(ui);
                if (ui >= N_TOT) break;
                AU d; d.tabsrc = nullptr; d.kc = nullptr; d.vc = nullptr; d.cp = 0; d.ntc = 0; d.lastv = 64; d.nqg = 4; d.tlo1 = 0; d.thi1 = -1; d.qpos0 = 0; d.kpos0 = 0;
                int kind;
                int idx = ui;
                if (idx < 16) kind = 5; else if (idx < 256) { kind = 0; idx -= 16; } else if (idx < 320) { kind = 1; idx -= 256; } else if (idx < 448) { kind = 3; idx -= 320; } else if (idx < 450) { kind = 4; idx = 128 + (idx - 448); }
                else if (idx < 454) { kind = 6; idx -= 450; } else if (idx < 726) { kind = 0; idx = 240 + (idx - 454); } else if (idx < 1750) { kind = 2; idx -= 726; } else { kind = 4; idx -= 1750; }
#ifdef PROBE_ONLY_KIND
                if (rep > 0 && kind != PROBE_ONLY_KIND) continue;
#endif
                if (rep > 0 && kind >= 5) continue;
                const bool smp_unit = (kind == 1 || kind == 3 || (kind == 4 && idx >= 128));
                if (smp_unit || kind == 6) {
                    if (tid == 0) {
                        unsigned* cnt = ctl + (kind == 6 ? CTL_SM : CTL_SI) + l; const unsigned want = (kind == 6) ? N_SMIX : (unsigned)N_SI;
                        while (__hip_atomic_load(cnt, __ATOMIC_RELAXED, __HIP_MEMORY_SCOPE_AGENT) < want) __builtin_amdgcn_s_sleep(8);
                        __builtin_amdgcn_fence(__ATOMIC_ACQUIRE, "agent");
                        asm volatile("s_waitcnt vmcnt(0)" ::: "memory");
                    }
                    __syncthreads();
                }
                if (kind >= 5) {
                    if (kind == 5) { pg8::Gemm g{XB, WIN + (size_t)l * 4096 * 1024, MROWS, 4096, 1024}; pg8::OneUnit S{64, idx}; pg8::EpiIn E{ws, out, l};
                        pg8::gemm_phase<pg8::EpiIn, pg8::OneUnit, false, true>(lds, g, S, E); }
                    else { pg8::Gemm g{YMIX, WOUT + (size_t)l * 1024 * 1024, MROWS, 1024, 1024}; pg8::OneUnit S{64, idx}; pg8::EpiOut E{ws, x_p, x_s, l, args.in[17], out};
                        pg8::gemm_phase<pg8::EpiOut, pg8::OneUnit, false, true>(lds, g, S, E); }
                }
                else if (kind == 0) {
                    const int u = 127 - (idx >> 2), h = idx & 3; const size_t r0 = (size_t)128 * u;
                    d.q = Z + r0 * ZLD + 3072 + 64 * h; d.nq = 128; d.nt = 2 * u + 2; d.kz = Z + 3328 + 64 * h; d.vz = Z + 3584 + 64 * h;
                    d.tlo0 = 0; d.thi0 = d.nt - 2; d.tlo1 = 0; d.thi1 = d.nt - 1; d.gate = Z + r0 * ZLD + 3840 + 64 * h; d.y = YMIX + r0 * 1024 + 768 + 64 * h;

#ifndef NO_ATTN0
                    attn_unit<0>(d, lds, lam, oml, subg);
#endif

                } else if (kind == 1) {
                    const int b = idx >> 2, h = idx & 3; const size_t r0 = (size_t)NPROMPT + 16 * b;
                    d.q = Z + r0 * ZLD + 3072 + 64 * h; d.nq = 16; d.nt = 65; d.ntc = 64; d.cp = 256;
                    d.kc = args.in[5] + ((size_t)(l * 16 + b) * 4096) * 256 + 64 * h; d.vc = args.in[6] + ((size_t)(l * 16 + b) * 4096) * 256 + 64 * h;
                    d.kz = Z + r0 * ZLD + 3328 + 64 * h; d.vz = Z + r0 * ZLD + 3584 + 64 * h; d.lastv = 16; d.nqg = 1; d.tlo0 = 0; d.thi0 = 64;
                    d.gate = Z + r0 * ZLD + 3840 + 64 * h; d.y = YMIX + r0 * 1024 + 768 + 64 * h;

#ifndef NO_ATTN0
                    attn_unit<0>(d, lds, lam, oml, subg);
#endif

                } else if (kind == 2 || kind == 3) {
                    int h;
                    if (kind == 2) {
                        h = idx & 7; const int cp = idx >> 3, c0 = max(0, 2 * cp - 8); const size_t r0 = (size_t)128 * cp;
                        d.q = Z + r0 * ZLD + 64 * h; d.nq = 128; d.nt = 2 * cp + 2 - c0; d.kz = Z + (size_t)64 * c0 * ZLD + 512 + 64 * h; d.vz = Z + (size_t)64 * c0 * ZLD + 1024 + 64 * h;
                        d.tlo0 = 0; d.thi0 = 2 * cp - c0; d.tlo1 = max(0, 2 * cp + 1 - 8) - c0; d.thi1 = 2 * cp + 1 - c0; d.qpos0 = 128 * cp; d.kpos0 = 64 * c0;
                        d.gate = Z + r0 * ZLD + 1536 + 64 * h; d.y = YMIX + r0 * 1024 + 64 * h;
                    } else {
                        h = idx & 7; const int b = idx >> 3; const size_t r0 = (size_t)NPROMPT + 16 * b;
                        d.q = Z + r0 * ZLD + 64 * h; d.nq = 16; d.nt = 9; d.ntc = 8; d.cp = 512;
                        d.kc = args.in[2] + ((size_t)(l * 16 + b) * 512) * 512 + 64 * h; d.vc = args.in[3] + ((size_t)(l * 16 + b) * 512) * 512 + 64 * h;
                        d.kz = Z + r0 * ZLD + 512 + 64 * h; d.vz = Z + r0 * ZLD + 1024 + 64 * h; d.lastv = 16; d.nqg = 1; d.tlo0 = 0; d.thi0 = 8; d.qpos0 = 512; d.kpos0 = 0;
                        d.gate = Z + r0 * ZLD + 1536 + 64 * h; d.y = YMIX + r0 * 1024 + 64 * h;
                    }
                    d.tabsrc = args.in[10] + (size_t)(l * 8 + h) * 257;

#ifndef NO_ATTN1
                    attn_unit<1>(d, lds, 0.f, 0, nullptr);
#endif

                } else {
                    int tq_ = threadIdx.x; asm volatile("" : "+v"(tq_));
                    const int c8 = (tq_ & 31) * 8, rr = tq_ >> 5;
                    const float* cw = args.in[11] + (size_t)l * 3 * 256 + c8;
                    float w0[8], w1[8], w2[8];
#pragma unroll
                    for (int j = 0; j < 8; ++j) { w0[j] = cw[j]; w1[j] = cw[256 + j]; w2[j] = cw[512 + j]; }
                    for (int g = 0; g < 8; ++g) {
                        const int row = 128 * idx + 16 * g + rr; const bool smp = row >= NPROMPT; const int t = smp ? ((row - NPROMPT) & 15) : row, b = (row - NPROMPT) >> 4;
                        const bf16_t* zr = Z + (size_t)row * ZLD;
                        float u0[8], u1[8], u2[8];
                        { const u32x4 c = *(const u32x4*)(zr + 2304 + c8), hh = *(const u32x4*)(zr + 2560 + c8);
#pragma unroll
                          for (int j = 0; j < 4; ++j) { u0[2 * j] = bf_lo(c[j]) * bf_lo(hh[j]); u0[2 * j + 1] = bf_hi(c[j]) * bf_hi(hh[j]); } }
                        if (t >= 1) { const u32x4 c = *(const u32x4*)(zr - ZLD + 2304 + c8), hh = *(const u32x4*)(zr - ZLD + 2560 + c8);
#pragma unroll
                          for (int j = 0; j < 4; ++j) { u1[2 * j] = bf_lo(c[j]) * bf_lo(hh[j]); u1[2 * j + 1] = bf_hi(c[j]) * bf_hi(hh[j]); } }
                        else if (smp) { const float* sp = args.in[4] + ((size_t)(l * 16 + b) * 2 + 1) * 256 + c8;
#pragma unroll
                          for (int j = 0; j < 8; ++j) u1[j] = sp[j]; }
                        else {
#pragma unroll
                          for (int j = 0; j < 8; ++j) u1[j] = 0.f; }
                        if (t >= 2) { const u32x4 c = *(const u32x4*)(zr - 2 * ZLD + 2304 + c8), hh = *(const u32x4*)(zr - 2 * ZLD + 2560 + c8);
#pragma unroll
                          for (int j = 0; j < 4; ++j) { u2[2 * j] = bf_lo(c[j]) * bf_lo(hh[j]); u2[2 * j + 1] = bf_hi(c[j]) * bf_hi(hh[j]); } }
                        else if (smp) { const float* sp = args.in[4] + ((size_t)(l * 16 + b) * 2 + t) * 256 + c8;
#pragma unroll
                          for (int j = 0; j < 8; ++j) u2[j] = sp[j]; }
                        else {
#pragma unroll
                          for (int j = 0; j < 8; ++j) u2[j] = 0.f; }
                        const u32x4 bb = *(const u32x4*)(zr + 2048 + c8), bg = *(const u32x4*)(zr + 2816 + c8);
                        float y[8];
#pragma unroll
                        for (int j = 0; j < 4; ++j) {
                            y[2 * j] = bf_lo(bb[j]) * (u2[2 * j] * w0[2 * j] + u1[2 * j] * w1[2 * j] + u0[2 * j] * w2[2 * j]) * bf_lo(bg[j]);
                            y[2 * j + 1] = bf_hi(bb[j]) * (u2[2 * j + 1] * w0[2 * j + 1] + u1[2 * j + 1] * w1[2 * j + 1] + u0[2 * j + 1] * w2[2 * j + 1]) * bf_hi(bg[j]); }
                        *(u32x4*)(YMIX + (size_t)row * 1024 + 512 + c8) = (u32x4){cvtpk(y[0], y[1]), cvtpk(y[2], y[3]), cvtpk(y[4], y[5]), cvtpk(y[6], y[7])};
                        float* so = nullptr;
                        if (!smp && row >= NPROMPT - 2) so = out + O_CONVP + (size_t)l * 512 + (size_t)(row - (NPROMPT - 2)) * 256 + c8;
                        if (smp && t >= 14) so = out + O_CONVS + (size_t)l * 8192 + (size_t)b * 512 + (size_t)(t - 14) * 256 + c8;
                        if (so) { *(f32x4*)so = (f32x4){u0[0], u0[1], u0[2], u0[3]}; *(f32x4*)(so + 4) = (f32x4){u0[4], u0[5], u0[6], u0[7]}; }
                    }
                }
                if (smp_unit || kind == 5) {
                    asm volatile("s_waitcnt vmcnt(0)" ::: "memory");
                    __syncthreads();
                    if (tid == 0) { __builtin_amdgcn_fence(__ATOMIC_RELEASE, "agent"); asm volatile("s_waitcnt vmcnt(0)" ::: "memory");
                        __hip_atomic_fetch_add(ctl + (kind == 5 ? CTL_SI : CTL_SM) + l, 1u, __ATOMIC_RELAXED, __HIP_MEMORY_SCOPE_AGENT); }
                }
            }
            }
        }
        xcd_barrier(xbar);
        {
            pg8::Gemm g{YMIX, WOUT + (size_t)l * 1024 * 1024, NPROMPT, 1024, 1024}; pg8::StaticOrder S; S.init(NPROMPT, 1024, G, bx);
            pg8::EpiOut E{ws, x_p, x_s, l, args.in[17], out};

#ifndef NO_GEMM2
            pg8::gemm_phase<pg8::EpiOut, pg8::StaticOrder, true, true>(lds, g, S, E);
#endif

            if (l == 1 && wave == 0 && bx < MROWS - NPROMPT) {
                int ln_ = threadIdx.x; asm volatile("" : "+v"(ln_)); ln_ &= 63;
                const int lane = ln_;
                const int m = NPROMPT + bx; const float rs = __builtin_amdgcn_rsqf(SSQ2[m] * (1.0f / 1024.0f) + 1e-6f);
#pragma unroll
                for (int j = 0; j < 4; ++j) { const f32x4 v = *((const f32x4*)(X1 + (size_t)m * 1024) + lane + 64 * j); *((f32x4*)(out + O_Y + (size_t)m * 1024) + lane + 64 * j) = v * rs * *((const f32x4*)args.in[17] + lane + 64 * j); }
            }
        }
        if (l == 0) xcd_barrier(xbar);
    }
}

extern "C" void kernel_launch(void* const* d_in, const int* in_sizes, int n_in, void* d_out, int out_size, void* d_ws, size_t ws_size, hipStream_t stream) {
    static int grid_blocks = 0;
    if (!grid_blocks) {
        if (n_in != 18 || (size_t)out_size != O_END || ws_size < WS_END) { fprintf(stderr, "kernel_launch: unexpected shapes n_in %d out %d ws %zu\n", n_in, out_size, ws_size); grid_blocks = -1; return; }
        int dev = 0, cus = 0, per_cu = 0;
        hipGetDevice(&dev); hipDeviceGetAttribute(&cus, hipDeviceAttributeMultiprocessorCount, dev);
        hipFuncSetAttribute((const void*)fwd_megakernel, hipFuncAttributeMaxDynamicSharedMemorySize, LDS_BYTES);
        hipOccupancyMaxActiveBlocksPerMultiprocessor(&per_cu, (const void*)fwd_megakernel, 512, LDS_BYTES);
        if (per_cu < 1) { fprintf(stderr, "kernel_launch: occupancy query says %d blocks per CU\n", per_cu); per_cu = 1; }
        if (per_cu > 1) per_cu = 1;
        grid_blocks = cus * per_cu;
    }
    if (grid_blocks < 0) return;
    hipMemsetAsync((char*)d_ws + WS_CTL, 0, CTL_BYTES, stream);
    Args a{};
    for (int i = 0; i < 18; ++i) a.in[i] = (const float*)d_in[i];
    a.out = (float*)d_out; a.ws = (unsigned char*)d_ws;
    void* kargs[] = {&a};
    hipError_t e = hipLaunchCooperativeKernel((const void*)fwd_megakernel, dim3(grid_blocks), dim3(512), kargs, LDS_BYTES, stream);
    if (e != hipSuccess) fprintf(stderr, "cooperative launch failed: %s (grid %d)\n", hipGetErrorString(e), grid_blocks);
}
```

Before: 1.259 ms.

## Process two attention heads per A-branch prompt work unit with dual tile buffers

Adds a DUAL attention mode in which each chunk-band prompt unit handles two adjacent heads. It stages both heads' K/V tiles into a doubled LDS buffer, keeps separate bias tables and accumulators, and writes both outputs, which halves the number of A-prompt units in the work queue. Thread and lane ids are also now derived from a wave-uniform wave index plus mbcnt instead of threadIdx.x, to help scalarisation. The gain is less per-unit overhead (queue atomics, syncs, Q/bias setup). The cost is more registers and LDS per unit and less parallelism for load balancing.

```diff
diff --git a/kernel.hip b/kernel.hip
--- a/kernel.hip
+++ b/kernel.hip
@@ -3,6 +3,7 @@
 #include <cstdio>
 #include <cstdint>
 namespace cg = cooperative_groups;
+__device__ __forceinline__ int lane_id_v() { int r; asm volatile("v_mbcnt_lo_u32_b32 %0, -1, 0\n\tv_mbcnt_hi_u32_b32 %0, -1, %0" : "=v"(r)); return r; }
 namespace pg8 {
 #define PG8_LAS __attribute__((address_space(3)))
 typedef unsigned short bf16_t;
@@ -143,8 +144,8 @@
     }
 };
 template <class Epi, class Sched, bool ALIGN_EPI = false, bool SP2 = false>
-__device__ __forceinline__ void gemm_phase(PG8_LAS unsigned char* lds, const Gemm g, const Sched& S, const Epi& E) {
-    int tid_ = threadIdx.x; asm volatile("" : "+v"(tid_));
+__device__ __forceinline__ void gemm_phase(PG8_LAS unsigned char* lds, const Gemm g, const Sched& S, const Epi& E, const int wv  ) {
+    int tid_ = wv * 64 + lane_id_v(); asm volatile("" : "+v"(tid_));
     const int tid = tid_, wid = __builtin_amdgcn_readfirstlane(tid >> 6), lane = tid & 63, wr = wid >> 2, wc = wid & 3, fr = lane & 15, fq = lane >> 4;
     const int K = g.K, nt = K / BK;
     unsigned voffA[2], voffB[2];
@@ -294,7 +295,7 @@
 #define MFMA32(a, b, c) __builtin_amdgcn_mfma_f32_32x32x16_bf16((a), (b), (c), 0, 0, 0)
 
 constexpr int KPITCH = 144, KT_BYTES = 64 * KPITCH, VT_BYTES = 8192, TILE_BYTES = KT_BYTES + VT_BYTES, BUF_BYTES = 2 * TILE_BYTES;
-constexpr int COMB_OFF = 2 * BUF_BYTES, COMB_WAVE = 17408, TAB_OFF = COMB_OFF + 4 * COMB_WAVE, TAB_N = 640, TAB_DDMAX = 576, MISC_OFF = TAB_OFF + TAB_N * 4 + 16, LDS_BYTES = 147456;
+constexpr int COMB_OFF = 2 * BUF_BYTES, COMB_WAVE = 17408, TAB_OFF = COMB_OFF + 4 * COMB_WAVE, TAB_N = 640, TAB_DDMAX = 576, TAB1_OFF = TAB_N * 4 + 16  , MISC_OFF = TAB_OFF + 2 * TAB1_OFF, LDS_BYTES = 147456;
 static_assert(MISC_OFF + 64 <= LDS_BYTES, "LDS map");
 constexpr float NEG_BIG = -1.0e30f, THR = 8.0f;
 #ifndef REDO_LIMIT
@@ -308,18 +309,22 @@
 #define ATTN_INL __forceinline__
 #endif
 template <int MODE  >
-__device__ ATTN_INL void attn_unit(const AU& d, ldsp lds, float lam, int lsel, const float* subg) {
-    constexpr bool WIDE = (MODE == 2), BIAS = (MODE != 0);
+__device__ ATTN_INL void attn_unit(const AU& d, ldsp lds, float lam, int lsel, const float* subg, const int wv) {
+    constexpr bool WIDE = (MODE == 2), BIAS = (MODE != 0), DUAL = (MODE == 3);
+    constexpr int NTI = DUAL ? 4 : 2, BUFB = NTI * TILE_BYTES;
+#define QC(MP) ((MODE == 0) ? (MP) * 32 : (DUAL ? (MP) * 64 : 0))
     constexpr int NMAP = (MODE == 1) ? 1 : 2, NSTEP = (MODE == 0) ? 2 : 4, NSUB = WIDE ? 2 : 1;
 #define KC(MP) ((MODE == 0) ? (MP) * 32 : 0)
-    int tid_ = threadIdx.x; asm volatile("" : "+v"(tid_));
-    const int tid = tid_, lane = tid & 63, wid = __builtin_amdgcn_readfirstlane(tid >> 6), qg = WIDE ? wid : (wid & 3), ks = WIDE ? 0 : (wid >> 2), r32 = lane & 31, hi = lane >> 5;
+    int tid_ = wv * 64 + lane_id_v(); asm volatile("" : "+v"(tid_));
+    const int tid = tid_, lane = tid & 63, wid = wv, qg = WIDE ? wid : (wid & 3), ks = WIDE ? 0 : (wid >> 2), r32 = lane & 31, hi = lane >> 5;
     int tlo = (qg >> 1) ? d.tlo1 : d.tlo0; int thi = (qg >> 1) ? d.thi1 : d.thi0; if (qg >= d.nqg) thi = -1;
     if (WIDE) { thi = d.tlo0 + wid; tlo = max(thi - 8, 0); }
     const int qoff0 = WIDE ? 64 * wid : 32 * qg;
     const LAS float* tab = (const LAS float*)(lds + TAB_OFF);
     float tabv0 = 0.f, tabv1 = 0.f;
-    if (BIAS) { tabv0 = d.tabsrc[min(max(TAB_DDMAX - tid, -128), 128) + 128]; if (tid + 512 < TAB_N) tabv1 = d.tabsrc[min(max(TAB_DDMAX - (tid + 512), -128), 128) + 128]; }
+    float tabv2 = 0.f, tabv3 = 0.f;
+    if (BIAS) { tabv0 = d.tabsrc[min(max(TAB_DDMAX - tid, -128), 128) + 128]; if (tid + 512 < TAB_N) tabv1 = d.tabsrc[min(max(TAB_DDMAX - (tid + 512), -128), 128) + 128];
+        if (DUAL) { tabv2 = d.tabsrc[257 + min(max(TAB_DDMAX - tid, -128), 128) + 128]; if (tid + 512 < TAB_N) tabv3 = d.tabsrc[257 + min(max(TAB_DDMAX - (tid + 512), -128), 128) + 128]; } }
     bf16x8 qf[NMAP][NSTEP];
     const ldsp Qw = lds + COMB_OFF + wid * 8192;
     if (WIDE) {
@@ -334,7 +339,7 @@
     for (int mp = 0; mp < (WIDE ? 0 : NMAP); ++mp) { int qrow = qoff0 + r32; if (qrow >= d.nq) qrow = d.nq - 1;
       const bf16_t* qp = d.q + (size_t)qrow * ZLD;
 #pragma unroll
-      for (int st = 0; st < NSTEP; ++st) qf[mp][st] = *(const bf16x8*)(qp + KC(mp) + st * 16 + hi * 8); }
+      for (int st = 0; st < NSTEP; ++st) qf[mp][st] = *(const bf16x8*)(qp + QC(mp) + st * 16 + hi * 8); }
     f32x16 O[NMAP][2]; float mref[NMAP], lsum[NMAP];
 #pragma unroll
     for (int mp = 0; mp < NMAP; ++mp) { mref[mp] = 0.f; lsum[mp] = 0.f;
@@ -346,11 +351,11 @@
     const int kwoff = lrow * KPITCH + lch * 16, vwoff = (lch >> 2) * 4096 + lrow * 64 + (lch & 3) * 16;
     const int kroff = r32 * KPITCH + hi * 16;
     const int vroff = (4 * hi + ((lane & 15) >> 2)) * 64 + ((lane >> 4) & 1) * 32 + (lane & 3) * 8;
-    u32x4 stK[2], stV[2];
+    u32x4 stK[NTI], stV[NTI];
     const int nit = (d.nt + 1) >> 1; bool started = false;
-#define AT_ISSUE(IT) do { if (!WIDE) _Pragma("unroll") for (int i_ = 0; i_ < 2; ++i_) { const int t_ = 2 * (IT) + i_; if (t_ < d.nt && t_ >= d.ntc) { int r_ = lrow; if (t_ == d.nt - 1 && r_ >= d.lastv) r_ = d.lastv - 1; \
-        const size_t off_ = ((size_t)(t_ - d.ntc) * 64 + r_) * ZLD + lch * 8; stK[i_] = *(const u32x4*)(d.kz + off_); stV[i_] = *(const u32x4*)(d.vz + off_); } } } while (0)
-#define AT_WRITE(IT, BUF) do { _Pragma("unroll") for (int i_ = 0; i_ < 2; ++i_) { const int t_ = 2 * (IT) + i_; if (t_ < d.nt) { u32x4 kk_, vv_; if (WIDE) { const size_t off_ = ((size_t)t_ * 64 + lrow) * ZLD + lch * 8; kk_ = *(const u32x4*)(d.kz + off_); vv_ = *(const u32x4*)(d.vz + off_); } else if (t_ >= d.ntc) { kk_ = stK[i_]; vv_ = stV[i_]; } else { \
+#define AT_ISSUE(IT) do { if (!WIDE) _Pragma("unroll") for (int i_ = 0; i_ < NTI; ++i_) { const int t_ = 2 * (IT) + (i_ & 1); if (t_ < d.nt && t_ >= d.ntc) { int r_ = lrow; if (t_ == d.nt - 1 && r_ >= d.lastv) r_ = d.lastv - 1; \
+        const size_t off_ = ((size_t)(t_ - d.ntc) * 64 + r_) * ZLD + lch * 8 + (i_ >> 1) * 64; stK[i_] = *(const u32x4*)(d.kz + off_); stV[i_] = *(const u32x4*)(d.vz + off_); } } } while (0)
+#define AT_WRITE(IT, BUF) do { _Pragma("unroll") for (int i_ = 0; i_ < NTI; ++i_) { const int t_ = 2 * (IT) + (i_ & 1); if (t_ < d.nt) { u32x4 kk_, vv_; if (WIDE) { const size_t off_ = ((size_t)t_ * 64 + lrow) * ZLD + lch * 8; kk_ = *(const u32x4*)(d.kz + off_); vv_ = *(const u32x4*)(d.vz + off_); } else if (t_ >= d.ntc) { kk_ = stK[i_]; vv_ = stV[i_]; } else { \
         const size_t off_ = ((size_t)t_ * 64 + lrow) * d.cp + lch * 8; const f32x4 a_ = *(const f32x4*)(d.kc + off_), b_ = *(const f32x4*)(d.kc + off_ + 4), c_ = *(const f32x4*)(d.vc + off_), e_ = *(const f32x4*)(d.vc + off_ + 4); \
         kk_ = (u32x4){cvtpk(a_[0], a_[1]), cvtpk(a_[2], a_[3]), cvtpk(b_[0], b_[1]), cvtpk(b_[2], b_[3])}; vv_ = (u32x4){cvtpk(c_[0], c_[1]), cvtpk(c_[2], c_[3]), cvtpk(e_[0], e_[1]), cvtpk(e_[2], e_[3])}; } \
         *(LAS u32x4*)((BUF) + i_ * TILE_BYTES + kwoff) = kk_; *(LAS u32x4*)((BUF) + i_ * TILE_BYTES + KT_BYTES + vwoff) = vv_; } } } while (0)
@@ -360,9 +365,10 @@
         asm volatile("global_load_dword %0, %1, off" : "=v"(pf_dummy) : "v"(p_) : "memory"); } } while (0)
     if (d.ntc > 0) { AT_TOUCH(1); AT_TOUCH(2); }
     AT_ISSUE(0);
-    if (BIAS) { ((LAS float*)(lds + TAB_OFF))[tid] = tabv0 * LOG2E; if (tid + 512 < TAB_N) ((LAS float*)(lds + TAB_OFF))[tid + 512] = tabv1 * LOG2E; }
+    if (BIAS) { ((LAS float*)(lds + TAB_OFF))[tid] = tabv0 * LOG2E; if (tid + 512 < TAB_N) ((LAS float*)(lds + TAB_OFF))[tid + 512] = tabv1 * LOG2E;
+        if (DUAL) { ((LAS float*)(lds + TAB_OFF + TAB1_OFF))[tid] = tabv2 * LOG2E; if (tid + 512 < TAB_N) ((LAS float*)(lds + TAB_OFF + TAB1_OFF))[tid + 512] = tabv3 * LOG2E; } }
     for (int it = 0; it < nit; ++it) {
-        const ldsp buf = lds + (it & 1) * BUF_BYTES;
+        const ldsp buf = lds + (it & 1) * BUFB;
         AT_WRITE(it, buf);
         __builtin_amdgcn_s_waitcnt(0); asm volatile("" : "+v"(pf_dummy));
         __syncthreads();
@@ -374,7 +380,7 @@
         bf16x8 kf0[2 * NSTEP];
         if (vis) {
 #pragma unroll
-            for (int st = 0; st < (WIDE ? 2 : NSTEP); ++st) { kf0[2 * st] = *(const LAS bf16x8*)(Kt + kroff + (st * 16) * 2); kf0[2 * st + 1] = *(const LAS bf16x8*)(Kt + kroff + 32 * KPITCH + (st * 16) * 2); }
+            for (int st = 0; st < ((WIDE || DUAL) ? 2 : NSTEP); ++st) { kf0[2 * st] = *(const LAS bf16x8*)(Kt + kroff + (st * 16) * 2); kf0[2 * st + 1] = *(const LAS bf16x8*)(Kt + kroff + 32 * KPITCH + (st * 16) * 2); }
         }
         __builtin_amdgcn_sched_barrier(0);
         if (sub == 0 && it + 1 < nit) AT_ISSUE(it + 1);
@@ -424,7 +430,7 @@
 #pragma unroll
               for (int st = 0; st < NSTEP; ++st) {
                   const bf16x8 q_ = QFRAG(0, st);
-                  const bf16x8 ka_ = (WIDE && st >= 2) ? *(const LAS bf16x8*)(Kt + kroff + (st * 16) * 2) : kf0[2 * st], kb_ = (WIDE && st >= 2) ? *(const LAS bf16x8*)(Kt + kroff + 32 * KPITCH + (st * 16) * 2) : kf0[2 * st + 1];
+                  const bf16x8 ka_ = ((WIDE || DUAL) && st >= 2) ? *(const LAS bf16x8*)(Kt + kroff + (st * 16) * 2) : kf0[2 * st], kb_ = ((WIDE || DUAL) && st >= 2) ? *(const LAS bf16x8*)(Kt + kroff + 32 * KPITCH + (st * 16) * 2) : kf0[2 * st + 1];
                   if (st == 0) { S0[0] = MFMA32(ka_, q_, negm_); S1[0] = MFMA32(kb_, q_, negm_); }
                   else { S0[0] = MFMA32(ka_, q_, S0[0]); S1[0] = MFMA32(kb_, q_, S1[0]); } }
               if (BIAS) AT_BIAS(0);
@@ -439,7 +445,7 @@
 #pragma unroll
                   for (int i = 0; i < 16; ++i) { const int k = crow(i, hi); if (k >= valid) S0[0][i] = NEG_BIG; if (k + 32 >= valid) S1[0][i] = NEG_BIG; } } }
             if (!started) AT_SLOW(0);
-            if (NMAP == 2) {
+            if (NMAP == 2 && !DUAL) {
                 constexpr int M1 = NMAP - 1;
                 bf16x8 kf1[4]; f32x16 negm1; bf16x8 wka = kf1[0], wkb = kf1[0];
                 bf16x8 wq = wka;
@@ -480,7 +486,7 @@
             lsum[0] += sa + sb;
             AT_VLOAD();
             AT_CVT(0);
-            if (NMAP == 2) {
+            if (NMAP == 2 && !DUAL) {
                 constexpr int M1 = NMAP - 1;
                 if (!started) AT_SLOW(M1);
                 sa = 0.f; sb = 0.f;
@@ -508,6 +514,20 @@
             } else {
 #pragma unroll
                 for (int j = 0; j < 8; ++j) O[0][j & 1] = MFMA32(AT_VF(j), Pf[j >> 1], O[0][j & 1]);
+            }
+            if (DUAL) {
+                constexpr int M1 = NMAP - 1;
+                const ldsp Kt1_ = Kt + 2 * TILE_BYTES; const LAS float* tab1_ = (const LAS float*)(lds + TAB_OFF + TAB1_OFF);
+                { const ldsp Kt = Kt1_, Vt = Kt1_ + KT_BYTES; const LAS float* tab = tab1_;
+                  AT_QK(M1);
+                  if (!started) AT_SLOW(M1);
+                  AT_EXPSUM(M1);
+                  if (started && __any(!(sa + sb <= REDO_LIMIT))) { AT_QK(M1); AT_SLOW(M1); AT_EXPSUM(M1); }
+                  lsum[M1] += sa + sb;
+                  AT_VLOAD();
+                  AT_CVT(M1);
+#pragma unroll
+                  for (int j = 0; j < 8; ++j) O[M1][j & 1] = MFMA32(AT_VF(j), Pf[j >> 1], O[M1][j & 1]); }
             }
 #undef AT_SLOW
 #undef AT_EXPSUM
@@ -584,23 +604,29 @@
             int sel_ = lsel; asm volatile("" : "+s"(sel_));
             fin = __builtin_amdgcn_rsqf(ss * (1.0f / 64.0f) + 1e-5f) * ((sel_ == 0) ? 0.8f : 0.6444909324090307f);
         } else fin = linv[0];
-        const int row = 32 * qg + r32;
+        int r32f_ = r32; asm volatile("" : "+v"(r32f_));
+        const int row = 32 * qg + r32f_;
         if (row < d.nq) {
+#pragma unroll
+          for (int m2 = 0; m2 < (DUAL ? 2 : 1); ++m2) {
+            const float finm = DUAL ? linv[m2] : fin;
 #pragma unroll
             for (int db = 0; db < 2; ++db)
 #pragma unroll
                 for (int g4 = 0; g4 < 4; ++g4) {
                     const int d0 = 32 * db + 8 * g4 + 4 * hi;
-                    const u32x2 gw = (MODE == 1) ? gpre[db * 4 + g4] : *(const u32x2*)(d.gate + (size_t)row * ZLD + d0);
+                    const u32x2 gw = (MODE == 1) ? gpre[db * 4 + g4] : *(const u32x2*)(d.gate + (size_t)row * ZLD + m2 * 64 + d0);
                     f32x4 sg = {1.f, 1.f, 1.f, 1.f}; if (MODE == 0) sg = *(const f32x4*)(subg + d0);
-                    const float y0 = O[0][db][4 * g4] * fin * sg[0] * bf_lo(gw.x), y1 = O[0][db][4 * g4 + 1] * fin * sg[1] * bf_hi(gw.x);
-                    const float y2 = O[0][db][4 * g4 + 2] * fin * sg[2] * bf_lo(gw.y), y3 = O[0][db][4 * g4 + 3] * fin * sg[3] * bf_hi(gw.y);
-                    *(u32x2*)(d.y + (size_t)row * 1024 + d0) = (u32x2){cvtpk(y0, y1), cvtpk(y2, y3)};
-                }
+                    const float y0 = O[m2][db][4 * g4] * finm * sg[0] * bf_lo(gw.x), y1 = O[m2][db][4 * g4 + 1] * finm * sg[1] * bf_hi(gw.x);
+                    const float y2 = O[m2][db][4 * g4 + 2] * finm * sg[2] * bf_lo(gw.y), y3 = O[m2][db][4 * g4 + 3] * finm * sg[3] * bf_hi(gw.y);
+                    *(u32x2*)(d.y + (size_t)row * 1024 + m2 * 64 + d0) = (u32x2){cvtpk(y0, y1), cvtpk(y2, y3)};
+                }
+          }
         }
     }
 }
 #undef KC
+#undef QC
 #undef QFRAG
 using namespace pg8;
 #ifndef P1_ALIGN
@@ -649,13 +675,13 @@
     if ((++_sp & 255u) == 0u) { if (xb_ld(&(bar)[XB_TMO])) break; if (_sp > XB_SPIN_CAP) { atomicAdd(&(bar)[XB_TMO], 1u); break; } } } } while (0)
 
 struct XcdBarrier {
-    unsigned* bar; unsigned x;
+    unsigned* bar; unsigned x; int wv;
     volatile LAS unsigned* st;
 };
 
-__device__ __forceinline__ XcdBarrier xcd_barrier_post(unsigned* bar, volatile LAS unsigned* st) {
-    XcdBarrier b; b.bar = bar; b.x = xb_xcc_id(); b.st = st;
-    if (threadIdx.x == 0) (void)xb_add(&bar[XB_XCNT(b.x)], 1u);
+__device__ __forceinline__ XcdBarrier xcd_barrier_post(unsigned* bar, volatile LAS unsigned* st, int wv) {
+    XcdBarrier b; b.bar = bar; b.x = xb_xcc_id(); b.st = st; b.wv = wv;
+    if (wv == 0 && lane_id_v() == 0) (void)xb_add(&bar[XB_XCNT(b.x)], 1u);
     return b;
 }
 __device__ __forceinline__ void xcd_barrier_complete(unsigned* bar, unsigned x, unsigned& nloc, unsigned& nx) {
@@ -675,7 +701,7 @@
 __device__ __forceinline__ void xcd_barrier(const XcdBarrier& b) {
     asm volatile("s_waitcnt vmcnt(0)" ::: "memory");
     __syncthreads();
-    if (threadIdx.x == 0) {
+    if (b.wv == 0 && lane_id_v() == 0) {
         unsigned* bar = b.bar;
         __builtin_amdgcn_s_waitcnt(0);
         unsigned nloc = b.st[0], nx = b.st[1];
@@ -720,7 +746,7 @@
     volatile LAS unsigned* xb_st = (volatile LAS unsigned*)(lds + MISC_OFF + 16);
     if (tid < 2) xb_st[tid] = 0u;
     __syncthreads();
-    const XcdBarrier xbar = xcd_barrier_post(ctl + CTL_XBAR, xb_st);
+    const XcdBarrier xbar = xcd_barrier_post(ctl + CTL_XBAR, xb_st, wave);
 
     {
         LAS float* scr = (LAS float*)(lds + wave * 16384);
@@ -761,9 +787,9 @@
             pg8::EpiIn E{ws, out, l};
 
 #ifndef NO_GEMM1
-            pg8::gemm_phase<pg8::EpiIn, pg8::StaticOrder, P1_ALIGN, true>(lds, g, S, E);
+            pg8::gemm_phase<pg8::EpiIn, pg8::StaticOrder, P1_ALIGN, true>(lds, g, S, E, wave);
 #ifdef PROBE_P1X
-            if (l == 0) { grid.sync(); pg8::gemm_phase<pg8::EpiIn, pg8::StaticOrder, true, true>(lds, g, S, E); }
+            if (l == 0) { grid.sync(); pg8::gemm_phase<pg8::EpiIn, pg8::StaticOrder, true, true>(lds, g, S, E, wave); }
 #endif
 #endif
 
@@ -776,16 +802,17 @@
             const float lam = __int_as_float(__builtin_amdgcn_readfirstlane(__float_as_int(__expf(d1) - __expf(d2) + lam_init))), dummy_oml_ = 0.f; const int oml = l;
             const float* subg = args.in[16] + l * 64;
             volatile LAS int* misc = (volatile LAS int*)(lds + MISC_OFF);
-            constexpr int N_SI = 16, N_PC = 512, N_SC = 64, N_PA = 1024, N_SA = 128, N_CV = 130, N_SO = 4, N_TOT = N_SI + N_PC + N_SC + N_PA + N_SA + N_CV + N_SO;
+            constexpr int N_SI = 16, N_PC = 512, N_SC = 64, N_PA = 512, N_SA = 128, N_CV = 130, N_SO = 4, N_TOT = N_SI + N_PC + N_SC + N_PA + N_SA + N_CV + N_SO;
             constexpr unsigned N_SMIX = N_SC + N_SA + 2;
 #ifndef PROBE_P2X
 #define PROBE_P2X 1
 #endif
             for (int rep = 0; rep < ((l == 0) ? PROBE_P2X : 1); ++rep) {
             if (rep > 0) grid.sync();
+            const bool t0 = (wave == 0 && lane_id_v() == 0);
             for (;;) {
                 __syncthreads();
-                if (tid == 0) misc[0] = (int)atomicAdd(ctl + CTL_Q0 + l + 2 * rep, 1u);
+                if (t0) misc[0] = (int)atomicAdd(ctl + CTL_Q0 + l + 2 * rep, 1u);
                 __syncthreads();
                 int ui = misc[0]; ui = __builtin_amdgcn_readfirstlane(ui);
                 if (ui >= N_TOT) break;
@@ -793,14 +820,14 @@
                 int kind;
                 int idx = ui;
                 if (idx < 16) kind = 5; else if (idx < 256) { kind = 0; idx -= 16; } else if (idx < 320) { kind = 1; idx -= 256; } else if (idx < 448) { kind = 3; idx -= 320; } else if (idx < 450) { kind = 4; idx = 128 + (idx - 448); }
-                else if (idx < 454) { kind = 6; idx -= 450; } else if (idx < 726) { kind = 0; idx = 240 + (idx - 454); } else if (idx < 1750) { kind = 2; idx -= 726; } else { kind = 4; idx -= 1750; }
+                else if (idx < 454) { kind = 6; idx -= 450; } else if (idx < 726) { kind = 0; idx = 240 + (idx - 454); } else if (idx < 1238) { kind = 2; idx -= 726; } else { kind = 4; idx -= 1238; }
 #ifdef PROBE_ONLY_KIND
                 if (rep > 0 && kind != PROBE_ONLY_KIND) continue;
 #endif
                 if (rep > 0 && kind >= 5) continue;
                 const bool smp_unit = (kind == 1 || kind == 3 || (kind == 4 && idx >= 128));
                 if (smp_unit || kind == 6) {
-                    if (tid == 0) {
+                    if (t0) {
                         unsigned* cnt = ctl + (kind == 6 ? CTL_SM : CTL_SI) + l; const unsigned want = (kind == 6) ? N_SMIX : (unsigned)N_SI;
                         while (__hip_atomic_load(cnt, __ATOMIC_RELAXED, __HIP_MEMORY_SCOPE_AGENT) < want) __builtin_amdgcn_s_sleep(8);
                         __builtin_amdgcn_fence(__ATOMIC_ACQUIRE, "agent");
@@ -810,9 +837,9 @@
                 }
                 if (kind >= 5) {
                     if (kind == 5) { pg8::Gemm g{XB, WIN + (size_t)l * 4096 * 1024, MROWS, 4096, 1024}; pg8::OneUnit S{64, idx}; pg8::EpiIn E{ws, out, l};
-                        pg8::gemm_phase<pg8::EpiIn, pg8::OneUnit, false, true>(lds, g, S, E); }
+                        pg8::gemm_phase<pg8::EpiIn, pg8::OneUnit, false, true>(lds, g, S, E, wave); }
                     else { pg8::Gemm g{YMIX, WOUT + (size_t)l * 1024 * 1024, MROWS, 1024, 1024}; pg8::OneUnit S{64, idx}; pg8::EpiOut E{ws, x_p, x_s, l, args.in[17], out};
-                        pg8::gemm_phase<pg8::EpiOut, pg8::OneUnit, false, true>(lds, g, S, E); }
+                        pg8::gemm_phase<pg8::EpiOut, pg8::OneUnit, false, true>(lds, g, S, E, wave); }
                 }
                 else if (kind == 0) {
                     const int u = 127 - (idx >> 2), h = idx & 3; const size_t r0 = (size_t)128 * u;
@@ -820,7 +847,7 @@
                     d.tlo0 = 0; d.thi0 = d.nt - 2; d.tlo1 = 0; d.thi1 = d.nt - 1; d.gate = Z + r0 * ZLD + 3840 + 64 * h; d.y = YMIX + r0 * 1024 + 768 + 64 * h;
 
 #ifndef NO_ATTN0
-                    attn_unit<0>(d, lds, lam, oml, subg);
+                    attn_unit<0>(d, lds, lam, oml, subg, wave);
 #endif
 
                 } else if (kind == 1) {
@@ -831,13 +858,13 @@
                     d.gate = Z + r0 * ZLD + 3840 + 64 * h; d.y = YMIX + r0 * 1024 + 768 + 64 * h;
 
 #ifndef NO_ATTN0
-                    attn_unit<0>(d, lds, lam, oml, subg);
+                    attn_unit<0>(d, lds, lam, oml, subg, wave);
 #endif
 
                 } else if (kind == 2 || kind == 3) {
                     int h;
                     if (kind == 2) {
-                        h = idx & 7; const int cp = idx >> 3, c0 = max(0, 2 * cp - 8); const size_t r0 = (size_t)128 * cp;
+                        h = 2 * (idx & 3); const int cp = idx >> 2, c0 = max(0, 2 * cp - 8); const size_t r0 = (size_t)128 * cp;
                         d.q = Z + r0 * ZLD + 64 * h; d.nq = 128; d.nt = 2 * cp + 2 - c0; d.kz = Z + (size_t)64 * c0 * ZLD + 512 + 64 * h; d.vz = Z + (size_t)64 * c0 * ZLD + 1024 + 64 * h;
                         d.tlo0 = 0; d.thi0 = 2 * cp - c0; d.tlo1 = max(0, 2 * cp + 1 - 8) - c0; d.thi1 = 2 * cp + 1 - c0; d.qpos0 = 128 * cp; d.kpos0 = 64 * c0;
                         d.gate = Z + r0 * ZLD + 1536 + 64 * h; d.y = YMIX + r0 * 1024 + 64 * h;
@@ -851,11 +878,11 @@
                     d.tabsrc = args.in[10] + (size_t)(l * 8 + h) * 257;
 
 #ifndef NO_ATTN1
-                    attn_unit<1>(d, lds, 0.f, 0, nullptr);
+                    if (kind == 2) attn_unit<3>(d, lds, 0.f, 0, nullptr, wave); else attn_unit<1>(d, lds, 0.f, 0, nullptr, wave);
 #endif
 
                 } else {
-                    int tq_ = threadIdx.x; asm volatile("" : "+v"(tq_));
+                    int tq_ = wave * 64 + lane_id_v(); asm volatile("" : "+v"(tq_));
                     const int c8 = (tq_ & 31) * 8, rr = tq_ >> 5;
                     const float* cw = args.in[11] + (size_t)l * 3 * 256 + c8;
                     float w0[8], w1[8], w2[8];
@@ -902,7 +929,7 @@
                 if (smp_unit || kind == 5) {
                     asm volatile("s_waitcnt vmcnt(0)" ::: "memory");
                     __syncthreads();
-                    if (tid == 0) { __builtin_amdgcn_fence(__ATOMIC_RELEASE, "agent"); asm volatile("s_waitcnt vmcnt(0)" ::: "memory");
+                    if (t0) { __builtin_amdgcn_fence(__ATOMIC_RELEASE, "agent"); asm volatile("s_waitcnt vmcnt(0)" ::: "memory");
                         __hip_atomic_fetch_add(ctl + (kind == 5 ? CTL_SI : CTL_SM) + l, 1u, __ATOMIC_RELAXED, __HIP_MEMORY_SCOPE_AGENT); }
                 }
             }
@@ -914,11 +941,11 @@
             pg8::EpiOut E{ws, x_p, x_s, l, args.in[17], out};
 
 #ifndef NO_GEMM2
-            pg8::gemm_phase<pg8::EpiOut, pg8::StaticOrder, true, true>(lds, g, S, E);
+            pg8::gemm_phase<pg8::EpiOut, pg8::StaticOrder, true, true>(lds, g, S, E, wave);
 #endif
 
             if (l == 1 && wave == 0 && bx < MROWS - NPROMPT) {
-                int ln_ = threadIdx.x; asm volatile("" : "+v"(ln_)); ln_ &= 63;
+                int ln_ = lane_id_v(); asm volatile("" : "+v"(ln_));
                 const int lane = ln_;
                 const int m = NPROMPT + bx; const float rs = __builtin_amdgcn_rsqf(SSQ2[m] * (1.0f / 1024.0f) + 1e-6f);
 #pragma unroll
```

Result: no change. 1.244 ms (-1.2%).
